# Performance work log

Measured on AMD Instinct MI355X. Metric: run time of the kernel, lower is better.

The kernel has to match this reference:

```python
"""Hybrid bidirectional encoder block with parallel head groups (Hymba-style).

Each layer: RMSNorm -> ONE combined input projection whose columns are split into
  (a) a Fourier head group (4 channel groups of 128): real part of the orthonormal
      2-D DFT over (positions, group channels), then a per-group linear map;
  (b) a differential-attention head group (4 heads): two softmax maps per head with
      T5 relative-position bias, (A1 - lambda*A2) V, per-head RMSNorm, (1 - lambda_init).
Group outputs are concatenated and passed through ONE output projection, added to the
residual. Then RMSNorm -> gated MLP with a centred depthwise conv (width 3) between
the up-projection and the SiLU gate -> residual add. Final RMSNorm.

Input  x: (BATCH, SEQ, D_MODEL) float32
Output  : (BATCH, SEQ, D_MODEL)
"""
import math
import jax, jax.numpy as jnp
from jax import lax

D_MODEL = 1024
BATCH = 4
SEQ = 4096
DEPTH = 1

MIX_WIDTH = D_MODEL
FOURIER_WIDTH = MIX_WIDTH // 2
N_FOURIER_GROUPS = 4
FOURIER_GROUP = FOURIER_WIDTH // N_FOURIER_GROUPS
DIFF_WIDTH = MIX_WIDTH - FOURIER_WIDTH
N_DIFF_HEADS = 4
DIFF_VDIM = DIFF_WIDTH // N_DIFF_HEADS
DIFF_QKDIM = DIFF_VDIM // 2
IN_PROJ_WIDTH = FOURIER_WIDTH + 3 * DIFF_WIDTH
D_FF = 2816
CONV_WIDTH = 3
NUM_BUCKETS = 32
MAX_DISTANCE = 128
Q_BLOCK = 128
EPS = 1e-6


def rms_norm(x, g):
    xf = x.astype(jnp.float32)
    y = xf * lax.rsqrt(jnp.mean(xf * xf, axis=-1, keepdims=True) + EPS)
    return (y * g.astype(jnp.float32)).astype(x.dtype)


def t5_bucket(rel):
    """Bidirectional T5 relative-position bucket; rel = key_pos - query_pos (int32)."""
    half = NUM_BUCKETS // 2
    max_exact = half // 2
    ret = (rel > 0).astype(jnp.int32) * half
    n = jnp.abs(rel)
    nf = jnp.maximum(n, 1).astype(jnp.float32)
    large = max_exact + (jnp.log(nf / max_exact) / math.log(MAX_DISTANCE / max_exact)
                         * (half - max_exact)).astype(jnp.int32)
    large = jnp.minimum(large, half - 1)
    return ret + jnp.where(n < max_exact, n, large)


def fourier_mixer(u, w, b):
    """u: (B,S,FOURIER_WIDTH); w: (G,C,C); b: (G,C)."""
    B, S, _ = u.shape
    ug = u.reshape(B, S, N_FOURIER_GROUPS, FOURIER_GROUP).astype(jnp.float32)
    f = jnp.fft.fftn(ug, axes=(1, 3), norm="ortho").real
    y = jnp.einsum('bsgc,gcd->bsgd', f, w.astype(jnp.float32)) + b.astype(jnp.float32)
    return y.reshape(B, S, FOURIER_WIDTH).astype(u.dtype)


def diff_attention(q, k, v, lam, rel_bias, subln_g, lambda_init):
    """q,k: (B,S,H,2,Dqk); v: (B,S,H,E); lam: scalar; rel_bias: (NUM_BUCKETS,H)."""
    B, S = q.shape[0], q.shape[1]
    nb = S // Q_BLOCK
    scale = DIFF_QKDIM ** -0.5
    qb = jnp.moveaxis(q.reshape(B, nb, Q_BLOCK, N_DIFF_HEADS, 2, DIFF_QKDIM), 1, 0)
    starts = jnp.arange(nb, dtype=jnp.int32) * Q_BLOCK
    kpos = jnp.arange(S, dtype=jnp.int32)

    def block(args):
        qblk, start = args
        qpos = start + jnp.arange(Q_BLOCK, dtype=jnp.int32)
        bucket = t5_bucket(kpos[None, :] - qpos[:, None])
        bias = jnp.moveaxis(rel_bias[bucket].astype(jnp.float32), -1, 0)
        logits = jnp.einsum('bqhmd,bkhmd->bhmqk', qblk, k,
                            preferred_element_type=jnp.float32) * scale
        logits = logits + bias[None, :, None]
        p = jax.nn.softmax(logits, axis=-1)
        a = p[:, :, 0] - lam * p[:, :, 1]
        return jnp.einsum('bhqk,bkhe->bqhe', a.astype(v.dtype), v)

    o = lax.map(block, (qb, starts))
    o = jnp.moveaxis(o, 0, 1).reshape(B, S, N_DIFF_HEADS, DIFF_VDIM)
    o = rms_norm(o, subln_g) * (1.0 - lambda_init)
    return o.reshape(B, S, DIFF_WIDTH)


def conv_ffn(h, w_up, conv_w, conv_b, w_down):
    """h: (B,S,D); w_up: (D,2F); conv_w: (3,2F); conv_b: (2F,); w_down: (F,D)."""
    S = h.shape[1]
    u = h @ w_up
    up = jnp.pad(u, ((0, 0), (1, 1), (0, 0)))
    c = (conv_w[0] * up[:, 0:S] + conv_w[1] * up[:, 1:S + 1]
         + conv_w[2] * up[:, 2:S + 2] + conv_b)
    gate, val = jnp.split(c, 2, axis=-1)
    return (jax.nn.silu(gate) * val) @ w_down


def setup_inputs(seed: int = 0) -> dict:
    key = jax.random.key(seed)
    ks = jax.random.split(key, 20)
    f32 = jnp.float32
    nrm = lambda k, shape, s: jax.random.normal(k, shape, f32) * s
    return {
        "x": nrm(ks[0], (BATCH, SEQ, D_MODEL), 1.0),
        "norm_mix_g": 1.0 + nrm(ks[1], (DEPTH, D_MODEL), 0.01),
        "w_in": nrm(ks[2], (DEPTH, D_MODEL, IN_PROJ_WIDTH), D_MODEL ** -0.5),
        "fourier_w": nrm(ks[3], (DEPTH, N_FOURIER_GROUPS, FOURIER_GROUP, FOURIER_GROUP), FOURIER_GROUP ** -0.5),
        "fourier_b": nrm(ks[4], (DEPTH, N_FOURIER_GROUPS, FOURIER_GROUP), 0.01),
        "lambda_q1": nrm(ks[5], (DEPTH, DIFF_QKDIM), 0.1),
        "lambda_k1": nrm(ks[6], (DEPTH, DIFF_QKDIM), 0.1),
        "lambda_q2": nrm(ks[7], (DEPTH, DIFF_QKDIM), 0.1),
        "lambda_k2": nrm(ks[8], (DEPTH, DIFF_QKDIM), 0.1),
        "subln_g": 1.0 + nrm(ks[9], (DEPTH, DIFF_VDIM), 0.01),
        "rel_bias": nrm(ks[10], (NUM_BUCKETS, N_DIFF_HEADS), 0.5),
        "w_out": nrm(ks[11], (DEPTH, MIX_WIDTH, D_MODEL), MIX_WIDTH ** -0.5),
        "norm_ffn_g": 1.0 + nrm(ks[12], (DEPTH, D_MODEL), 0.01),
        "w_up": nrm(ks[13], (DEPTH, D_MODEL, 2 * D_FF), D_MODEL ** -0.5),
        "conv_w": nrm(ks[14], (DEPTH, CONV_WIDTH, 2 * D_FF), CONV_WIDTH ** -0.5),
        "conv_b": nrm(ks[15], (DEPTH, 2 * D_FF), 0.01),
        "w_down": nrm(ks[16], (DEPTH, D_FF, D_MODEL), D_FF ** -0.5),
        "norm_final_g": 1.0 + nrm(ks[17], (D_MODEL,), 0.01),
    }


def reference(x, norm_mix_g, w_in, fourier_w, fourier_b, lambda_q1, lambda_k1,
              lambda_q2, lambda_k2, subln_g, rel_bias, w_out, norm_ffn_g, w_up,
              conv_w, conv_b, w_down, norm_final_g):
    B, S, _ = x.shape
    for l in range(DEPTH):
        lambda_init = 0.8 - 0.6 * math.exp(-0.3 * l)
        h = rms_norm(x, norm_mix_g[l])
        p = h @ w_in[l]
        pf = p[..., :FOURIER_WIDTH]
        pq = p[..., FOURIER_WIDTH:FOURIER_WIDTH + DIFF_WIDTH]
        pk = p[..., FOURIER_WIDTH + DIFF_WIDTH:FOURIER_WIDTH + 2 * DIFF_WIDTH]
        pv = p[..., FOURIER_WIDTH + 2 * DIFF_WIDTH:]
        y_f = fourier_mixer(pf, fourier_w[l], fourier_b[l])
        q = pq.reshape(B, S, N_DIFF_HEADS, 2, DIFF_QKDIM)
        k = pk.reshape(B, S, N_DIFF_HEADS, 2, DIFF_QKDIM)
        v = pv.reshape(B, S, N_DIFF_HEADS, DIFF_VDIM)
        lam = (jnp.exp(jnp.sum(lambda_q1[l].astype(jnp.float32) * lambda_k1[l].astype(jnp.float32)))
               - jnp.exp(jnp.sum(lambda_q2[l].astype(jnp.float32) * lambda_k2[l].astype(jnp.float32)))
               + lambda_init)
        y_a = diff_attention(q, k, v, lam, rel_bias, subln_g[l], lambda_init)
        x = x + jnp.concatenate([y_f, y_a], axis=-1) @ w_out[l]
        x = x + conv_ffn(rms_norm(x, norm_ffn_g[l]), w_up[l], conv_w[l], conv_b[l], w_down[l])
    return rms_norm(x, norm_final_g)
```

## Files before the change

kernel.hip:

```cpp
#include <hip/hip_runtime.h>
#include <hip/hip_bf16.h>
#include <cstdio>
#include <cstdint>

#ifndef MK_N_LAUNCHES
#define MK_N_LAUNCHES 1
#endif
constexpr int N_PHASES = 10;

constexpr int D = 1024, BATCH = 4, SEQ = 4096, M = BATCH * SEQ, FW = 512, NH = 4, DFF = 2816, NUP = 2 * DFF;
constexpr float EPS = 1e-6f, LOG2E = 1.4426950408889634f;

namespace pg8 {
#define PG8_LAS __attribute__((address_space(3)))
typedef unsigned short bf16_t;
typedef short bf16x8 __attribute__((ext_vector_type(8)));
typedef float f32x4 __attribute__((ext_vector_type(4)));
typedef unsigned u32x4 __attribute__((ext_vector_type(4)));
typedef unsigned u32x2 __attribute__((ext_vector_type(2)));
constexpr int BM = 256, BK = 64, HALF = 128, HTB = HALF * BK * 2, STAGE_BYTES = 8 * HTB, NXCD = 8, WGM = 8;

__host__ __device__ __forceinline__ int lds_byte(int r, int c) { const int st = (r >> 4) * 2 + (c >> 5), rr = r & 15, cc = c & 31, ob = rr * 64 + cc * 2; return st * 1024 + (ob ^ (((ob >> 9) & 1) << 5)); }
__host__ __device__ __forceinline__ void stage_rc(int b, int& R, int& C) { const int st = b / 1024, sb = b % 1024, swz = sb ^ (((sb >> 9) & 1) << 5); R = (st >> 1) * 16 + swz / 64; C = (st & 1) * 32 + (swz % 64) / 2; }
__host__ __device__ __forceinline__ int perm32(int rho) { const int n = rho >> 4, i = rho & 15; return 8 * (i >> 2) + 4 * n + (i & 3); }

struct Unit { int pm, pn; };
struct Gemm { const bf16_t* A; const bf16_t* Bt; int K; size_t tstepA, hstepA, tstepB, hstepB; int pmsh; size_t bpm; };
struct OneUnit { int pm, pn; bool has; __device__ __forceinline__ bool next(int i, Unit& u) const { if (i > 0 || !has) return false; u.pm = pm; u.pn = pn; return true; } };

struct StaticOrder {
    int nM, nN, nwg, G, c;
    __host__ __device__ void init(int nM_, int nN_, int G_, int c_) { nM = nM_; nN = nN_; nwg = nM * nN; G = G_; c = c_; }
    __host__ __device__ bool next(int i, Unit& u) const {
        const long L = (long)i * G + c; if (L >= nwg) return false;
        int wgid = (int)L; { const int q = nwg / NXCD, r = nwg % NXCD, xcd = wgid % NXCD, off = wgid / NXCD; wgid = (xcd < r ? xcd * (q + 1) : r * (q + 1) + (xcd - r) * q) + off; }
        const int nig = WGM * nN, gid = wgid / nig, fm = gid * WGM, gsz = (nM - fm) < WGM ? (nM - fm) : WGM;
        u.pm = fm + ((wgid % nig) % gsz); u.pn = (wgid % nig) / gsz; return true;
    }
};

__device__ __forceinline__ unsigned cvt_pk_bf16(float lo, float hi) { unsigned r; asm volatile("v_cvt_pk_bf16_f32 %0, %1, %2" : "=v"(r) : "v"(lo), "v"(hi)); return r; }


struct EpiQKV {
    static constexpr bool PERM = true, NEEDS_SYNC = false;
    bf16_t* O; size_t split_stride; float scale0;
    __device__ __forceinline__ void operator()(const f32x4 (&acc)[2][2][4][2], const Unit& u, int wr, int wc, int fr, int fq) const {
        const int row0 = u.pm * BM + wr * 64 + fr; int colt = u.pn * BM; bf16_t* base = O;
        const int t = colt / 512; base += (size_t)t * split_stride; colt -= t * 512; const float sc = (t == 0) ? scale0 : 1.f;
        const int col0 = colt + wc * 32 + 8 * fq;
#pragma unroll
        for (int ai = 0; ai < 2; ++ai)
#pragma unroll
            for (int m = 0; m < 4; ++m) { bf16_t* rowp = base + (size_t)(row0 + ai * HALF + m * 16) * 512 + col0;
#pragma unroll
                for (int bj = 0; bj < 2; ++bj) { f32x4 v0 = acc[ai][bj][m][0] * sc, v1 = acc[ai][bj][m][1] * sc;
                    u32x4 w; w.x = cvt_pk_bf16(v0[0], v0[1]); w.y = cvt_pk_bf16(v0[2], v0[3]); w.z = cvt_pk_bf16(v1[0], v1[1]); w.w = cvt_pk_bf16(v1[2], v1[3]);
                    *(u32x4*)(rowp + bj * HALF) = w; } }
    }
};
struct EpiEO {
    static constexpr bool PERM = true, NEEDS_SYNC = false;
    bf16_t* EO;
    __device__ __forceinline__ void operator()(const f32x4 (&acc)[2][2][4][2], const Unit& u, int wr, int wc, int fr, int fq) const {
        const int b = u.pn >> 3, s0 = (u.pn & 7) * 256 + wc * 32 + 8 * fq, part = u.pm >> 1;
#pragma unroll
        for (int ai = 0; ai < 2; ++ai)
#pragma unroll
            for (int m = 0; m < 4; ++m) { const int d = (u.pm & 1) * BM + ai * HALF + wr * 64 + m * 16 + fr;
                bf16_t* rowp = EO + ((size_t)part * 2048 * 2048 + (size_t)(b * 512 + d) * 2048 + s0);
#pragma unroll
                for (int bj = 0; bj < 2; ++bj) { const f32x4 v0 = acc[ai][bj][m][0], v1 = acc[ai][bj][m][1];
                    u32x4 w; w.x = cvt_pk_bf16(v0[0], v0[1]); w.y = cvt_pk_bf16(v0[2], v0[3]); w.z = cvt_pk_bf16(v1[0], v1[1]); w.w = cvt_pk_bf16(v1[2], v1[3]);
                    *(u32x4*)(rowp + bj * HALF) = w; } }
    }
};
struct EpiDFT {
    static constexpr bool PERM = true, NEEDS_SYNC = false;
    bf16_t* YC; const float* fb; const float* u2048;
    __device__ __forceinline__ void operator()(const f32x4 (&acc)[2][2][4][2], const Unit& u, int wr, int wc, int fr, int fq) const {
        const int type = u.pm >> 3, b = u.pn >> 1, d0 = (u.pn & 1) * 256 + wc * 32 + 8 * fq;
        f32x4 bv[2][2], uv[2][2];
#pragma unroll
        for (int bj = 0; bj < 2; ++bj)
#pragma unroll
            for (int n = 0; n < 2; ++n) { bv[bj][n] = type ? (f32x4){0.f, 0.f, 0.f, 0.f} : *(const f32x4*)(fb + d0 + bj * HALF + 4 * n);
                                          uv[bj][n] = type ? (f32x4){0.f, 0.f, 0.f, 0.f} : *(const f32x4*)(u2048 + b * 512 + d0 + bj * HALF + 4 * n); }
        const float sg = type ? -1.f : 1.f;
#pragma unroll
        for (int ai = 0; ai < 2; ++ai)
#pragma unroll
            for (int m = 0; m < 4; ++m) { const int sp = (u.pm & 7) * BM + ai * HALF + wr * 64 + m * 16 + fr; const float par = (sp & 1) ? -1.f : 1.f;
                bf16_t* row1 = YC + ((size_t)(b * 4096 + sp) * 1536 + type * 512 + d0);
                bf16_t* row2 = YC + ((size_t)(b * 4096 + ((4096 - sp) & 4095)) * 1536 + type * 512 + d0);
#pragma unroll
                for (int bj = 0; bj < 2; ++bj) { const f32x4 t0 = acc[ai][bj][m][0], t1 = acc[ai][bj][m][1];
                    const f32x4 c0 = uv[bj][0] * par + bv[bj][0], c1 = uv[bj][1] * par + bv[bj][1];
                    const f32x4 v0 = t0 * sg + c0, v1 = t1 * sg + c1;
                    u32x4 w; w.x = cvt_pk_bf16(v0[0], v0[1]); w.y = cvt_pk_bf16(v0[2], v0[3]); w.z = cvt_pk_bf16(v1[0], v1[1]); w.w = cvt_pk_bf16(v1[2], v1[3]);
                    *(u32x4*)(row1 + bj * HALF) = w;
                    if (sp != 0) { const f32x4 x0 = t0 + c0, x1 = t1 + c1;
                        u32x4 w2; w2.x = cvt_pk_bf16(x0[0], x0[1]); w2.y = cvt_pk_bf16(x0[2], x0[3]); w2.z = cvt_pk_bf16(x1[0], x1[1]); w2.w = cvt_pk_bf16(x1[2], x1[3]);
                        *(u32x4*)(row2 + bj * HALF) = w2; } } }
    }
};
struct EpiResF32 {
    static constexpr bool PERM = false, NEEDS_SYNC = false;
    const float* base; float* out;
    __device__ __forceinline__ void operator()(const f32x4 (&acc)[2][2][4][2], const Unit& u, int wr, int wc, int fr, int fq) const {
        const int row0 = u.pm * BM + wr * 64 + fr, col0 = u.pn * BM + wc * 32 + 4 * fq;
#pragma unroll
        for (int ai = 0; ai < 2; ++ai)
#pragma unroll
            for (int m = 0; m < 4; ++m) { const size_t off = (size_t)(row0 + ai * HALF + m * 16) * 1024 + col0;
#pragma unroll
                for (int bj = 0; bj < 2; ++bj)
#pragma unroll
                    for (int n = 0; n < 2; ++n) { const f32x4 bs = *(const f32x4*)(base + off + bj * HALF + n * 16); *(f32x4*)(out + off + bj * HALF + n * 16) = bs + acc[ai][bj][m][n]; } }
    }
};

__device__ __forceinline__ float dpp_shr1(float old, float src) { return __builtin_bit_cast(float, __builtin_amdgcn_update_dpp(__builtin_bit_cast(int, old), __builtin_bit_cast(int, src), 0x111, 0xf, 0xf, false)); }
__device__ __forceinline__ float dpp_shl1(float old, float src) { return __builtin_bit_cast(float, __builtin_amdgcn_update_dpp(__builtin_bit_cast(int, old), __builtin_bit_cast(int, src), 0x101, 0xf, 0xf, false)); }
__device__ __forceinline__ float dpp_ror1(float src) { return __builtin_bit_cast(float, __builtin_amdgcn_update_dpp(0, __builtin_bit_cast(int, src), 0x121, 0xf, 0xf, false)); }
__device__ __forceinline__ float dpp_rol1(float src) { return __builtin_bit_cast(float, __builtin_amdgcn_update_dpp(0, __builtin_bit_cast(int, src), 0x12F, 0xf, 0xf, false)); }

struct EpiConvAct {
    static constexpr bool PERM = true, NEEDS_SYNC = true;
    bf16_t* ACT; const float* conv_w; const float* conv_b; PG8_LAS float* xch;
    __device__ __forceinline__ void operator()(const f32x4 (&acc)[2][2][4][2], const Unit& u, int wr, int wc, int fr, int fq) const {
        const int tc0 = wc * 32 + 8 * fq;
#pragma unroll
        for (int ai = 0; ai < 2; ++ai) { const int ch = 2 * ai + wr;
#pragma unroll
            for (int bj = 0; bj < 2; ++bj)
#pragma unroll
                for (int n = 0; n < 2; ++n) {
                    if (fr == 0)  *(PG8_LAS f32x4*)(xch + (ch * 2 + 0) * 256 + bj * HALF + tc0 + 4 * n) = acc[ai][bj][0][n];
                    if (fr == 15) *(PG8_LAS f32x4*)(xch + (ch * 2 + 1) * 256 + bj * HALF + tc0 + 4 * n) = acc[ai][bj][3][n]; } }
        asm volatile("s_waitcnt lgkmcnt(0)" ::: "memory"); __builtin_amdgcn_s_barrier(); asm volatile("" ::: "memory");
        const int jg = u.pn * HALF + tc0;
#pragma unroll
        for (int n = 0; n < 2; ++n) {
            f32x4 w0[2], w1[2], w2[2], cb[2];
#pragma unroll
            for (int bj = 0; bj < 2; ++bj) { const int ch = bj * DFF + jg + 4 * n;
                w0[bj] = *(const f32x4*)(conv_w + ch); w1[bj] = *(const f32x4*)(conv_w + NUP + ch); w2[bj] = *(const f32x4*)(conv_w + 2 * NUP + ch); cb[bj] = *(const f32x4*)(conv_b + ch); }
#pragma unroll
            for (int ai = 0; ai < 2; ++ai) { const int ch = 2 * ai + wr;
                f32x4 xup[2], xdn[2];
#pragma unroll
                for (int bj = 0; bj < 2; ++bj) {
                    xup[bj] = *(const PG8_LAS f32x4*)(xch + (((ch + 3) & 3) * 2 + 1) * 256 + bj * HALF + tc0 + 4 * n);
                    xdn[bj] = *(const PG8_LAS f32x4*)(xch + (((ch + 1) & 3) * 2 + 0) * 256 + bj * HALF + tc0 + 4 * n); }
#pragma unroll
                for (int m = 0; m < 4; ++m) {
                    const int tr = ai * HALF + wr * 64 + m * 16 + fr; const int g = u.pm * 254 - 1 + tr;
                    const bool has_up = (g & 4095) != 0, has_dn = (g & 4095) != 4095;
                    float cv[2][4];
#pragma unroll
                    for (int bj = 0; bj < 2; ++bj)
#pragma unroll
                        for (int e = 0; e < 4; ++e) {
                            const float cur = acc[ai][bj][m][n][e];
                            float up, dn;
                            if (m == 0) up = dpp_shr1(xup[bj][e], cur); else up = dpp_shr1(dpp_ror1(acc[ai][bj][m - 1][n][e]), cur);
                            if (m == 3) dn = dpp_shl1(xdn[bj][e], cur); else dn = dpp_shl1(dpp_rol1(acc[ai][bj][m + 1][n][e]), cur);
                            up = has_up ? up : 0.f; dn = has_dn ? dn : 0.f;
                            cv[bj][e] = w0[bj][e] * up + (w1[bj][e] * cur + (w2[bj][e] * dn + cb[bj][e]));
                        }
                    float a[4];
#pragma unroll
                    for (int e = 0; e < 4; ++e) { const float gt = cv[0][e]; const float sg = __builtin_amdgcn_rcpf(1.f + __builtin_amdgcn_exp2f(-LOG2E * gt)); a[e] = gt * sg * cv[1][e]; }
                    u32x2 w; w.x = cvt_pk_bf16(a[0], a[1]); w.y = cvt_pk_bf16(a[2], a[3]);
                    if (tr >= 1 && tr <= 254 && g < M) *(u32x2*)(ACT + (size_t)g * DFF + jg + 4 * n) = w;
                }
            }
        }
        asm volatile("s_waitcnt lgkmcnt(0)" ::: "memory"); __builtin_amdgcn_s_barrier(); asm volatile("" ::: "memory");
    }
};

template <class Epi, class Sched>
__device__ __forceinline__ void gemm_phase(PG8_LAS unsigned char* lds, const Gemm g, const Sched& S, const Epi& E) {
    const int tid = threadIdx.x, wid = __builtin_amdgcn_readfirstlane(tid >> 6), lane = tid & 63, wr = wid >> 2, wc = wid & 3, fr = lane & 15, fq = lane >> 4;
    const int K = g.K, nt = K / BK;
    unsigned voffA[2], voffB[2];
#pragma unroll
    for (int i = 0; i < 2; ++i) { int R, C; stage_rc(tid * 16 + i * 8192, R, C); const int Rb = Epi::PERM ? ((R & ~31) + perm32(R & 31)) : R;
        voffA[i] = (unsigned)(R * K + C) * 2u; voffB[i] = (unsigned)(Rb * K + C) * 2u; }
    const size_t kstep = (size_t)(BK * 2);
    const size_t hsA = g.hstepA, hsB = g.hstepB;
    const unsigned ldsw = (unsigned)wid * 1024u;
    const int aoff = lds_byte(wr * 64 + fr, fq * 8), boff = lds_byte(wc * 32 + fr, fq * 8);
#define PG8_SA(b, h) (((b) * 2 + (h)) * HTB)
#define PG8_SB(b, h) ((4 + (b) * 2 + (h)) * HTB)
#define PG8_STAGE(bufoff, gbase, voff) do { _Pragma("unroll") for (int _i = 0; _i < 2; ++_i) \
        __builtin_amdgcn_global_load_lds((const unsigned*)((const char*)(gbase) + (voff)[_i]), (PG8_LAS unsigned*)(lds + (bufoff) + ldsw + _i * 8192), 16, 0, 0); } while (0)
#define PG8_LDA(dst, b, h) do { _Pragma("unroll") for (int m = 0; m < 4; ++m) _Pragma("unroll") for (int k = 0; k < 2; ++k) dst[m][k] = *(const PG8_LAS bf16x8*)(lds + PG8_SA(b, h) + aoff + m * 2048 + k * 1024); } while (0)
#define PG8_LDB(dst, b, h) do { _Pragma("unroll") for (int n = 0; n < 2; ++n) _Pragma("unroll") for (int k = 0; k < 2; ++k) dst[n][k] = *(const PG8_LAS bf16x8*)(lds + PG8_SB(b, h) + boff + n * 2048 + k * 1024); } while (0)
#define PG8_MMA(ai, bj, At, Bt) do { __builtin_amdgcn_s_setprio(1); _Pragma("unroll") for (int m = 0; m < 4; ++m) _Pragma("unroll") for (int n = 0; n < 2; ++n) _Pragma("unroll") for (int k = 0; k < 2; ++k) \
        acc[ai][bj][m][n] = __builtin_amdgcn_mfma_f32_16x16x32_bf16(Bt[n][k], At[m][k], acc[ai][bj][m][n], 0, 0, 0); __builtin_amdgcn_s_setprio(0); } while (0)
#define PG8_WAIT_V(n) asm volatile("s_waitcnt vmcnt(" #n ")" ::: "memory")
#define PG8_WAIT_L(n) asm volatile("s_waitcnt lgkmcnt(" #n ")" ::: "memory")
#define PG8_BAR __builtin_amdgcn_s_barrier()
#define PG8_SCHED __builtin_amdgcn_sched_barrier(0)
    Unit cur, nxt; int ui = 0;
    if (!S.next(0, cur)) return;
    f32x4 acc[2][2][4][2];
#pragma unroll
    for (int a = 0; a < 2; ++a)
#pragma unroll
        for (int b = 0; b < 2; ++b)
#pragma unroll
            for (int m = 0; m < 4; ++m)
#pragma unroll
                for (int n = 0; n < 2; ++n) acc[a][b][m][n] = (f32x4){0.f, 0.f, 0.f, 0.f};
    bf16x8 At[4][2], B0[2][2], B1[2][2];
    const char* cA = (const char*)g.A + (size_t)cur.pm * g.tstepA; const char* cB = (const char*)g.Bt + (size_t)cur.pn * g.tstepB + (size_t)(cur.pm >> g.pmsh) * g.bpm;
    PG8_STAGE(PG8_SB(0, 0), cB, voffB); PG8_STAGE(PG8_SB(0, 1), cB + hsB, voffB); PG8_STAGE(PG8_SA(0, 0), cA, voffA); PG8_STAGE(PG8_SA(0, 1), cA + hsA, voffA);
    if (wr == 1) PG8_BAR;
    PG8_WAIT_V(2); PG8_BAR;
    PG8_STAGE(PG8_SB(1, 0), cB + kstep, voffB); PG8_STAGE(PG8_SA(1, 0), cA + kstep, voffA); PG8_STAGE(PG8_SB(1, 1), cB + hsB + kstep, voffB);
    PG8_WAIT_V(6); PG8_BAR;
    for (;;) {
        const bool has_next = S.next(ui + 1, nxt);
        const char* nA = has_next ? (const char*)g.A + (size_t)nxt.pm * g.tstepA : cA; const char* nB = has_next ? (const char*)g.Bt + (size_t)nxt.pn * g.tstepB + (size_t)(nxt.pm >> g.pmsh) * g.bpm : cB;
        for (int t = 0; t < nt; t += 2) {
            const bool last = (t == nt - 2);
            const char* a1 = cA + (size_t)(t + 1) * kstep;
            const char* a2 = last ? nA : cA + (size_t)(t + 2) * kstep; const char* b2 = last ? nB : cB + (size_t)(t + 2) * kstep;
            const char* a3 = a2 + kstep; const char* b3 = b2 + kstep;
            PG8_LDB(B0, 0, 0); PG8_LDB(B1, 0, 1); PG8_SCHED; PG8_LDA(At, 0, 0); PG8_STAGE(PG8_SA(1, 1), a1 + hsA, voffA);
            PG8_WAIT_V(8); PG8_WAIT_L(0); PG8_BAR; PG8_MMA(0, 0, At, B0); PG8_MMA(0, 1, At, B1); PG8_BAR; PG8_SCHED;
            PG8_LDA(At, 0, 1); PG8_STAGE(PG8_SB(0, 0), b2, voffB); PG8_STAGE(PG8_SB(0, 1), b2 + hsB, voffB); PG8_STAGE(PG8_SA(0, 0), a2, voffA);
            PG8_WAIT_V(8); PG8_WAIT_L(0); PG8_BAR; PG8_MMA(1, 0, At, B0); PG8_MMA(1, 1, At, B1); PG8_BAR; PG8_SCHED;
            PG8_LDB(B0, 1, 0); PG8_LDB(B1, 1, 1); PG8_SCHED; PG8_LDA(At, 1, 0); PG8_STAGE(PG8_SA(0, 1), a2 + hsA, voffA);
            PG8_WAIT_V(8); PG8_WAIT_L(0); PG8_BAR; PG8_MMA(0, 0, At, B0); PG8_MMA(0, 1, At, B1); PG8_BAR; PG8_SCHED;
            PG8_LDA(At, 1, 1); PG8_STAGE(PG8_SB(1, 0), b3, voffB); PG8_STAGE(PG8_SB(1, 1), b3 + hsB, voffB); PG8_STAGE(PG8_SA(1, 0), a3, voffA);
            PG8_WAIT_V(8); PG8_WAIT_L(0); PG8_BAR; PG8_MMA(1, 0, At, B0); PG8_MMA(1, 1, At, B1); PG8_BAR; PG8_SCHED;
        }
        if (wr == 0) PG8_BAR;
        E(acc, cur, wr, wc, fr, fq);
        if (!has_next) break;
#pragma unroll
        for (int a = 0; a < 2; ++a)
#pragma unroll
            for (int b = 0; b < 2; ++b)
#pragma unroll
                for (int m = 0; m < 4; ++m)
#pragma unroll
                    for (int n = 0; n < 2; ++n) acc[a][b][m][n] = (f32x4){0.f, 0.f, 0.f, 0.f};
        cur = nxt; cA = nA; cB = nB; ++ui;
        if (wr == 1) PG8_BAR;
    }
    PG8_WAIT_V(0);
    PG8_BAR;
#undef PG8_SA
#undef PG8_SB
#undef PG8_STAGE
#undef PG8_LDA
#undef PG8_LDB
#undef PG8_MMA
#undef PG8_WAIT_V
#undef PG8_WAIT_L
#undef PG8_BAR
#undef PG8_SCHED
}
}

namespace att {
using bf16 = __hip_bfloat16;
using bf16x8 = __attribute__((ext_vector_type(8))) short;
using s16x4  = __attribute__((ext_vector_type(4))) short;
using f32x16 = __attribute__((ext_vector_type(16))) float;
using f32x4  = __attribute__((ext_vector_type(4))) float;
using u32x4  = __attribute__((ext_vector_type(4))) unsigned;
constexpr int NW = 8, QBLK = 32, KVBLK = 64, LDK = 512;
constexpr size_t SHM_V = KVBLK * 128 * 2, SHM_K = KVBLK * 128 * 2;
constexpr int OFF_V = 0, OFF_K = 2 * (int)SHM_V, OFF_WS = OFF_K + 2 * (int)SHM_K, OFF_TB = OFF_WS + NW * 64 * 4, OFF_X = OFF_TB + 2304, XS = 132, X_FLOATS = 32 * XS;
constexpr int LDS_BYTES = OFF_X + 4 * X_FLOATS * 4;
constexpr float THRL = 8.f * LOG2E;
#define KSWZ(row, colB) ((row) * 256 + ((colB) ^ (((row) & 7) << 4)))
#define SBAR() __builtin_amdgcn_sched_barrier(0)
__device__ __forceinline__ int crow(int r, int hi) { return (r & 3) + 8 * (r >> 2) + 4 * hi; }
__device__ __forceinline__ unsigned cvtpk(float lo, float hi) { unsigned r; asm volatile("v_cvt_pk_bf16_f32 %0, %1, %2" : "=v"(r) : "v"(lo), "v"(hi)); return r; }
__device__ __forceinline__ int t5_bucket(int rel) {
    const int n = rel < 0 ? -rel : rel; int v;
    if (n < 8) v = n; else if (n < 12) v = 8; else if (n < 16) v = 9; else if (n < 23) v = 10; else if (n < 32) v = 11; else if (n < 46) v = 12; else if (n < 64) v = 13; else if (n < 91) v = 14; else v = 15;
    return (rel > 0 ? 16 : 0) + v;
}
__device__ __forceinline__ void partialSM(f32x16& p0, f32x16& p1, float& m_reg, float& mn, float& alpha) {
  float pmax = p0[0];
#pragma unroll
  for (int r = 1; r < 16; ++r) pmax = fmaxf(pmax, p0[r]);
#pragma unroll
  for (int r = 0; r < 16; ++r) pmax = fmaxf(pmax, p1[r]);
  { auto rr = __builtin_amdgcn_permlane32_swap(__float_as_uint(pmax), __float_as_uint(pmax), false, false);
    pmax = fmaxf(__uint_as_float(rr[0]), __uint_as_float(rr[1])); }
  if (__builtin_expect(__all(pmax - m_reg <= THRL), 1)) { mn = m_reg; alpha = 1.f; }
  else { mn = fmaxf(m_reg, pmax); alpha = __builtin_amdgcn_exp2f(m_reg - mn); m_reg = mn; }
#pragma unroll
  for (int r = 0; r < 16; ++r) p0[r] = p0[r] - mn;
#pragma unroll
  for (int r = 0; r < 16; ++r) p1[r] = p1[r] - mn;
#pragma unroll
  for (int r = 0; r < 16; ++r) p0[r] = __builtin_amdgcn_exp2f(p0[r]);
}
__device__ __forceinline__ void finishSM(f32x16& p0, f32x16& p1, float alpha, float& l_reg, bf16x8& pa0, bf16x8& pa1, bf16x8& pa2, bf16x8& pa3) {
#pragma unroll
  for (int r = 0; r < 16; ++r) p1[r] = __builtin_amdgcn_exp2f(p1[r]);
  float ps = 0;
#pragma unroll
  for (int r = 0; r < 16; ++r) ps += p0[r];
#pragma unroll
  for (int r = 0; r < 16; ++r) ps += p1[r];
  { auto rr = __builtin_amdgcn_permlane32_swap(__float_as_uint(ps), __float_as_uint(ps), false, false);
    ps = __uint_as_float(rr[0]) + __uint_as_float(rr[1]); }
  l_reg = l_reg * alpha + ps;
#define PK4(P, BASE, OUT) do { unsigned a0 = cvtpk(P[BASE + 0], P[BASE + 1]), a1 = cvtpk(P[BASE + 2], P[BASE + 3]);   \
    unsigned b0 = cvtpk(P[BASE + 4], P[BASE + 5]), b1 = cvtpk(P[BASE + 6], P[BASE + 7]);                              \
    auto r0 = __builtin_amdgcn_permlane32_swap(a0, b0, false, false); auto r1 = __builtin_amdgcn_permlane32_swap(a1, b1, false, false); \
    u32x4 w = {r0[0], r1[0], r0[1], r1[1]}; OUT = *reinterpret_cast<bf16x8*>(&w); } while (0)
  PK4(p0, 0, pa0); PK4(p0, 8, pa1); PK4(p1, 0, pa2); PK4(p1, 8, pa3);
#undef PK4
}
__device__ __forceinline__ void qkt(f32x16& p0, f32x16& p1, const bf16* Ks, const bf16x8* qr, int r32, int hi, int mp) {
#pragma unroll
  for (int d0 = 0; d0 < 4; ++d0) { int cb = (mp * 64 + d0 * 16 + hi * 8) * 2;
    bf16x8 b0 = *reinterpret_cast<const bf16x8*>((const char*)Ks + KSWZ(r32, cb));
    bf16x8 b1 = *reinterpret_cast<const bf16x8*>((const char*)Ks + KSWZ(32 + r32, cb));
    p0 = __builtin_amdgcn_mfma_f32_32x32x16_bf16(b0, qr[d0], p0, 0, 0, 0);
    p1 = __builtin_amdgcn_mfma_f32_32x32x16_bf16(b1, qr[d0], p1, 0, 0, 0); }
}
__device__ __forceinline__ void binit(f32x16& p0, f32x16& p1, const float* tb, int j, int qw0  , int qpos, int hi) {
  const int relmin = 64 * j - (qw0 + 31), relmax = 64 * j + 63 - qw0;
  if (relmax <= -128) { const float c = tb[0];
#pragma unroll
    for (int r = 0; r < 16; ++r) { p0[r] = c; p1[r] = c; } }
  else if (relmin >= 128) { const float c = tb[512];
#pragma unroll
    for (int r = 0; r < 16; ++r) { p0[r] = c; p1[r] = c; } }
  else { const float* t = tb + (64 * j - qpos + 256 + 4 * hi);
#pragma unroll
    for (int r = 0; r < 16; ++r) { p0[r] = t[(r & 3) + 8 * (r >> 2)]; p1[r] = t[32 + (r & 3) + 8 * (r >> 2)]; } }
}
__device__ __forceinline__ int v_st(int k, int c) { const int kk = (k & ~0xC) | ((k & 4) << 1) | ((k & 8) >> 1); return ((kk >> 3) * 4 + (c >> 5)) * 512 + ((kk & 7) * 32 + (c & 31)) * 2; }
__device__ __forceinline__ int v_rd_base(int lane) { return ((lane & 3) << 3) | (((lane >> 2) & 3) << 6) | (((lane >> 4) & 1) << 5) | (((lane >> 5) & 1) << 8); }
constexpr int v_rd_off(int d0, int ks, int half) { return d0 * 512 + ks * 4096 + half * 2048; }
template <int OFF> __device__ __forceinline__ s16x4 tr_read(int vb) {
  s16x4 r; asm volatile("ds_read_b64_tr_b16 %0, %1 offset:%2" : "=&v"(r) : "v"(vb), "i"(OFF) : "memory"); return r;
}
template <int D0> __device__ __forceinline__ void pv_one(f32x16& od, int vb, bf16x8 pa0, bf16x8 pa1, bf16x8 pa2, bf16x8 pa3) {
  const s16x4 l0 = tr_read<v_rd_off(D0, 0, 0)>(vb), h0 = tr_read<v_rd_off(D0, 0, 1)>(vb), l1 = tr_read<v_rd_off(D0, 1, 0)>(vb), h1 = tr_read<v_rd_off(D0, 1, 1)>(vb);
  const s16x4 l2 = tr_read<v_rd_off(D0, 2, 0)>(vb), h2 = tr_read<v_rd_off(D0, 2, 1)>(vb), l3 = tr_read<v_rd_off(D0, 3, 0)>(vb), h3 = tr_read<v_rd_off(D0, 3, 1)>(vb);
  asm volatile("s_waitcnt lgkmcnt(0)" ::: "memory"); SBAR();
#define PK(L, H) (bf16x8){L[0], L[1], L[2], L[3], H[0], H[1], H[2], H[3]}
  od = __builtin_amdgcn_mfma_f32_32x32x16_bf16(pa0, PK(l0, h0), od, 0, 0, 0);
  od = __builtin_amdgcn_mfma_f32_32x32x16_bf16(pa1, PK(l1, h1), od, 0, 0, 0);
  od = __builtin_amdgcn_mfma_f32_32x32x16_bf16(pa2, PK(l2, h2), od, 0, 0, 0);
  od = __builtin_amdgcn_mfma_f32_32x32x16_bf16(pa3, PK(l3, h3), od, 0, 0, 0);
#undef PK
}
__device__ __forceinline__ void pv_d0(f32x16* o, int vb, bf16x8 pa0, bf16x8 pa1, bf16x8 pa2, bf16x8 pa3) {
  pv_one<0>(o[0], vb, pa0, pa1, pa2, pa3); pv_one<1>(o[1], vb, pa0, pa1, pa2, pa3); pv_one<2>(o[2], vb, pa0, pa1, pa2, pa3); pv_one<3>(o[3], vb, pa0, pa1, pa2, pa3);
}

__device__ __forceinline__ void attn_unit(int b, int h, int qblk, const bf16* __restrict__ Q, const bf16* __restrict__ K, const bf16* __restrict__ V,
                                          unsigned short* __restrict__ YC, const float* __restrict__ rel_bias, const float* __restrict__ subln_g, float lam, char* lds) {
  const int tid = threadIdx.x, wid = __builtin_amdgcn_readfirstlane(tid >> 6), lane = tid & 63, r32 = lane & 31, hi = lane >> 5;
  const int qg = wid & 3, mp = wid >> 2;
  bf16* V_lds = (bf16*)(lds + OFF_V); bf16* K_lds = (bf16*)(lds + OFF_K);
  float* ws = (float*)(lds + OFF_WS) + wid * 64; float* li_l = ws; float* al_l = ws + 32;
  float* tb = (float*)(lds + OFF_TB);
  for (int i = tid; i < 513; i += 512) tb[i] = rel_bias[t5_bucket(i - 256) * 4 + h] * LOG2E;
  const long tok0 = (long)b * SEQ; const int q0 = qblk * 128, qw0 = q0 + qg * 32, qpos = qw0 + r32;
  float m_reg = -1e30f, l_reg = 0; f32x16 o[4] = {}; bf16x8 qr[4];
  const bf16* Qw = Q + (tok0 + qpos) * LDK + h * 128 + mp * 64 + hi * 8;
#pragma unroll
  for (int d0 = 0; d0 < 4; ++d0) qr[d0] = *reinterpret_cast<const bf16x8*>(Qw + d0 * 16);
  const bf16* Kh = K + tok0 * LDK + h * 128; const bf16* Vh = V + tok0 * LDK + h * 128;
  const int sr = tid >> 4, sc = (tid & 15) * 8, vst0 = v_st(sr, sc), vst1 = v_st(32 + sr, sc);
  const int vb0 = (int)(uintptr_t)V_lds + v_rd_base(lane); const unsigned voff = (unsigned)((sr * LDK + sc) * 2);
  struct { bf16x8 vs0, vs1, ks0, ks1; } sr_[1];
#define SLOAD(i, k0) do { const char* kb_ = (const char*)Kh + (size_t)(k0) * (LDK * 2); const char* vb_ = (const char*)Vh + (size_t)(k0) * (LDK * 2); \
    sr_[i].vs0 = *reinterpret_cast<const bf16x8*>(vb_ + voff); sr_[i].vs1 = *reinterpret_cast<const bf16x8*>(vb_ + 32 * LDK * 2 + voff); \
    sr_[i].ks0 = *reinterpret_cast<const bf16x8*>(kb_ + voff); sr_[i].ks1 = *reinterpret_cast<const bf16x8*>(kb_ + 32 * LDK * 2 + voff); } while (0)
#define SWRITE(bb, i) do { *(bf16x8*)((char*)V_lds + (bb) * SHM_V + vst0) = sr_[i].vs0;          \
    *(bf16x8*)((char*)V_lds + (bb) * SHM_V + vst1) = sr_[i].vs1; int kc = sc * 2;               \
    *(bf16x8*)((char*)K_lds + (bb) * SHM_K + KSWZ(sr, kc)) = sr_[i].ks0;                       \
    *(bf16x8*)((char*)K_lds + (bb) * SHM_K + KSWZ(32 + sr, kc)) = sr_[i].ks1; } while (0)
#define SWAIT() asm volatile("s_waitcnt vmcnt(0)" ::: "memory")
#define RESC(a) do { if (__any((a) < 1.f)) { if (hi == 0) al_l[r32] = (a); asm volatile("s_waitcnt lgkmcnt(0)" ::: "memory"); \
    _Pragma("unroll") for (int d = 0; d < 4; ++d) _Pragma("unroll") for (int r = 0; r < 16; ++r) o[d][r] *= al_l[crow(r, hi)]; } } while (0)
  f32x16 pA0, pA1, pB0, pB1; float mnA, mnB, alA, alB; bf16x8 pa0, pa1, pa2, pa3; constexpr int NT = SEQ / KVBLK;
  constexpr int SE = 0, SO = 0;
  SLOAD(SE, 0); asm volatile("s_waitcnt vmcnt(0)" ::: "memory"); SWRITE(0, SE); __syncthreads();
  binit(pA0, pA1, tb, 0, qw0, qpos, hi);
  qkt(pA0, pA1, K_lds, qr, r32, hi, mp); partialSM(pA0, pA1, m_reg, mnA, alA);
  SLOAD(SO, KVBLK);
  SWAIT(); SWRITE(1, SO); __syncthreads();
  for (int j = 1; j + 1 < NT; j += 2) {
    binit(pB0, pB1, tb, j, qw0, qpos, hi);
    SBAR(); qkt(pB0, pB1, (bf16*)((char*)K_lds + SHM_K), qr, r32, hi, mp);
    finishSM(pA0, pA1, alA, l_reg, pa0, pa1, pa2, pa3); SBAR();
    SLOAD(SO, (j + 1) * KVBLK); SBAR();
    pv_d0(o, vb0, pa0, pa1, pa2, pa3); partialSM(pB0, pB1, m_reg, mnB, alB);
    __syncthreads(); SWAIT(); SWRITE(0, SE);
    RESC(alB); __syncthreads();
    binit(pA0, pA1, tb, j + 1, qw0, qpos, hi);
    SBAR(); qkt(pA0, pA1, K_lds, qr, r32, hi, mp);
    finishSM(pB0, pB1, alB, l_reg, pa0, pa1, pa2, pa3); SBAR();
    SLOAD(SE, (j + 2) * KVBLK); SBAR();
    pv_d0(o, vb0 + (int)SHM_V, pa0, pa1, pa2, pa3); partialSM(pA0, pA1, m_reg, mnA, alA);
    __syncthreads(); SWAIT(); SWRITE(1, SO);
    RESC(alA); __syncthreads();
  }
  binit(pB0, pB1, tb, NT - 1, qw0, qpos, hi);
  SBAR(); qkt(pB0, pB1, (bf16*)((char*)K_lds + SHM_K), qr, r32, hi, mp);
  finishSM(pA0, pA1, alA, l_reg, pa0, pa1, pa2, pa3); SBAR();
  pv_d0(o, vb0, pa0, pa1, pa2, pa3); partialSM(pB0, pB1, m_reg, mnB, alB);
  __syncthreads(); RESC(alB);
  finishSM(pB0, pB1, alB, l_reg, pa0, pa1, pa2, pa3); SBAR();
  pv_d0(o, vb0 + (int)SHM_V, pa0, pa1, pa2, pa3);
  if (hi == 0) li_l[r32] = l_reg; asm volatile("s_waitcnt lgkmcnt(0)" ::: "memory");
  float rli[16]; const float scm = (mp == 0) ? 1.f : lam;
#pragma unroll
  for (int r = 0; r < 16; ++r) rli[r] = scm * __builtin_amdgcn_rcpf(li_l[crow(r, hi)]);
  float* X = (float*)(lds + OFF_X) + qg * X_FLOATS;
  if (mp == 1) {
#pragma unroll
    for (int r = 0; r < 16; ++r)
#pragma unroll
      for (int d0 = 0; d0 < 4; ++d0) X[crow(r, hi) * XS + d0 * 32 + r32] = o[d0][r] * rli[r];
  }
  __syncthreads();
  if (mp == 0) {
#pragma unroll
    for (int r = 0; r < 16; ++r)
#pragma unroll
      for (int d0 = 0; d0 < 4; ++d0) { float* p = &X[crow(r, hi) * XS + d0 * 32 + r32]; *p = o[d0][r] * rli[r] - *p; }
    asm volatile("s_waitcnt lgkmcnt(0)" ::: "memory");
    const int row = lane >> 1, hf = lane & 1;
    f32x4 v[16]; float ss = 0.f;
#pragma unroll
    for (int i = 0; i < 16; ++i) { v[i] = *(const f32x4*)&X[row * XS + hf * 64 + i * 4]; ss += (v[i][0] * v[i][0] + v[i][1] * v[i][1]) + (v[i][2] * v[i][2] + v[i][3] * v[i][3]); }
    ss += __shfl_xor(ss, 1);
    const float rs = 0.8f / sqrtf(ss * (1.f / 128.f) + EPS);
    unsigned short* dst = YC + (size_t)(tok0 + qw0 + row) * 1536 + 1024 + h * 128 + hf * 64;
#pragma unroll
    for (int i = 0; i < 8; ++i) { const f32x4 g0 = *(const f32x4*)(subln_g + hf * 64 + i * 8), g1 = *(const f32x4*)(subln_g + hf * 64 + i * 8 + 4);
      const f32x4 a = v[2 * i] * g0 * rs, c = v[2 * i + 1] * g1 * rs;
      u32x4 w = {cvtpk(a[0], a[1]), cvtpk(a[2], a[3]), cvtpk(c[0], c[1]), cvtpk(c[2], c[3])}; *(u32x4*)(dst + i * 8) = w; }
  }
  __syncthreads();
#undef SLOAD
#undef SWRITE
#undef SWAIT
#undef RESC
}
#undef SBAR
}

constexpr int NWAVES = 8;
constexpr size_t MiB = 1u << 20;
constexpr size_t WS_CTL = 0, CTL_ZERO_BYTES = 64 * 1024;
constexpr size_t WS_G = 1 * MiB;
constexpr size_t WS_U2048 = 1 * MiB + 768 * 1024;
constexpr size_t WS_WQKV = 2 * MiB;
constexpr size_t WS_WF = 5 * MiB;
constexpr size_t WS_WO = 7 * MiB;
constexpr size_t WS_WUP = 10 * MiB;
constexpr size_t WS_WD = 21 * MiB;
constexpr size_t WS_XN = 27 * MiB;
constexpr int XN_ROWS = 1 + M + 129;
constexpr size_t WS_Q = 60 * MiB, WS_K = 76 * MiB, WS_V = 92 * MiB;
constexpr size_t WS_HE = 108 * MiB;
constexpr size_t WS_EO = 140 * MiB;
constexpr size_t WS_DM = 156 * MiB;
constexpr size_t WS_YC = 172 * MiB;
constexpr size_t WS_ACT = 60 * MiB;
constexpr size_t WS_END = 220 * MiB;
static_assert(WS_XN + (size_t)XN_ROWS * 2048 <= WS_Q && WS_ACT + (size_t)M * DFF * 2 <= WS_DM && WS_YC + (size_t)M * 1536 * 2 <= WS_END, "ws map");
constexpr int CW_TMO = 0, CW_BAR = 4096;

constexpr int RING_OFF = 0, RING_BYTES = 131072;
constexpr int XCH_OFF = RING_BYTES;
constexpr int LDSCTL_OFF = 147456, MISC_OFF = LDSCTL_OFF + 320;
constexpr int LDS_BYTES = LDSCTL_OFF + 1024;
static_assert(att::LDS_BYTES <= LDSCTL_OFF && XCH_OFF + 8192 <= LDSCTL_OFF, "LDS map");

#define GAS __attribute__((address_space(1)))
#define LAS __attribute__((address_space(3)))
typedef unsigned short bf16;
typedef unsigned v4u __attribute__((ext_vector_type(4)));
typedef float f32x4 __attribute__((ext_vector_type(4)));
typedef GAS unsigned gu32;
#define RLX_AGENT __ATOMIC_RELAXED, __HIP_MEMORY_SCOPE_AGENT
#define LDS_WAIT() asm volatile("s_waitcnt lgkmcnt(0)" ::: "memory")
#define VM_WAIT() asm volatile("s_waitcnt vmcnt(0)" ::: "memory")
__device__ __forceinline__ unsigned f2bf(float f) { unsigned u = __builtin_bit_cast(unsigned, f); return (u + 0x7fffu + ((u >> 16) & 1u)) >> 16; }
__device__ __forceinline__ unsigned pk2(float lo, float hi) { return f2bf(lo) | (f2bf(hi) << 16); }

#define XB_TMO      128
#define XB_XCNT(j)  (256  + 64 * (j))
#define XB_XSUB(j)  (1280 + 64 * (j))
#define XB_XGEN(j)  (2304 + 64 * (j))
#define XB_TOP      3328
#define XB_TOPGEN   3392
#define XCD_BAR_WORDS 3456
#define XB_SPIN_CAP (1u << 22)
__device__ __forceinline__ unsigned xb_ld(unsigned* p)              { return __hip_atomic_load(p, __ATOMIC_RELAXED, __HIP_MEMORY_SCOPE_AGENT); }
__device__ __forceinline__ unsigned xb_add(unsigned* p, unsigned v) { return __hip_atomic_fetch_add(p, v, __ATOMIC_RELAXED, __HIP_MEMORY_SCOPE_AGENT); }
__device__ __forceinline__ unsigned xb_xcc_id() { return (unsigned)__builtin_amdgcn_s_getreg((3 << 11) | 20) & 0xFu; }
#define XB_SPIN(cond, bar) do { unsigned _sp = 0; while (cond) { __builtin_amdgcn_s_sleep(1); \
    if ((++_sp & 255u) == 0u) { if (xb_ld(&(bar)[XB_TMO])) break; if (_sp > XB_SPIN_CAP) { atomicAdd(&(bar)[XB_TMO], 1u); break; } } } } while (0)
struct XcdBarrier { unsigned* bar; unsigned x; volatile LAS unsigned* st; };
__device__ __forceinline__ XcdBarrier xcd_barrier_post(unsigned* bar, volatile LAS unsigned* st) {
    XcdBarrier b; b.bar = bar; b.x = xb_xcc_id(); b.st = st;
    if (threadIdx.x == 0) (void)xb_add(&bar[XB_XCNT(b.x)], 1u);
    return b;
}
__device__ __forceinline__ void xcd_barrier_complete(unsigned* bar, unsigned x, unsigned& nloc, unsigned& nx) {
    const unsigned G = gridDim.x * gridDim.y * gridDim.z;
    unsigned sum, cnt, mine, sp = 0u;
    for (;;) {
        sum = 0u; cnt = 0u; mine = 0u;
#pragma unroll
        for (unsigned j = 0; j < 16; ++j) { const unsigned c = xb_ld(&bar[XB_XCNT(j)]); sum += c; cnt += (c > 0u) ? 1u : 0u; mine = (j == x) ? c : mine; }
        if (sum == G) break;
        __builtin_amdgcn_s_sleep(1);
        if ((++sp & 255u) == 0u) { if (xb_ld(&bar[XB_TMO])) break; if (sp > XB_SPIN_CAP) { atomicAdd(&bar[XB_TMO], 1u); break; } }
    }
    nloc = mine > 0u ? mine : 1u; nx = cnt > 0u ? cnt : 1u;
}
__device__ __forceinline__ void xcd_barrier(const XcdBarrier& b) {
    asm volatile("s_waitcnt vmcnt(0)" ::: "memory");
    __syncthreads();
    if (threadIdx.x == 0) {
        unsigned* bar = b.bar;
        __builtin_amdgcn_s_waitcnt(0);
        unsigned nloc = b.st[0], nx = b.st[1];
        if (nloc == 0u) { xcd_barrier_complete(bar, b.x, nloc, nx); b.st[0] = nloc; b.st[1] = nx; }
        const unsigned old = xb_add(&bar[XB_XSUB(b.x)], 1u);
        const unsigned gen = old / nloc;
        if (old + 1u == (gen + 1u) * nloc) {
            __builtin_amdgcn_fence(__ATOMIC_RELEASE, "agent");
            asm volatile("s_waitcnt vmcnt(0)" ::: "memory");
            const unsigned og = xb_add(&bar[XB_TOP], 1u);
            const unsigned tg = og / nx;
            if (og + 1u == (tg + 1u) * nx) xb_add(&bar[XB_TOPGEN], 1u);
            else XB_SPIN(xb_ld(&bar[XB_TOPGEN]) == tg, bar);
            __builtin_amdgcn_fence(__ATOMIC_ACQUIRE, "agent");
            xb_add(&bar[XB_XGEN(b.x)], 1u);
            asm volatile("s_waitcnt vmcnt(0)" ::: "memory");
        } else {
            XB_SPIN(xb_ld(&bar[XB_XGEN(b.x)]) == gen, bar);
            __builtin_amdgcn_fence(__ATOMIC_ACQUIRE, "agent");
            asm volatile("s_waitcnt vmcnt(0)" ::: "memory");
        }
    }
    __syncthreads();
}

struct Frame {
    LAS unsigned char* lds;
    volatile LAS unsigned* MISC;
    gu32* ctl;
    int tid, lane, wave, vcu, G;
};
__device__ __forceinline__ float wave_sum(float v) {
#pragma unroll
    for (int o = 1; o < 64; o <<= 1) v += __shfl_xor(v, o);
    return v;
}
__device__ __forceinline__ void p0_transpose_item(const float* W, int ldw, bf16* WT, int ldt, LAS float* scr, int kb, int nb, int lane) {
    const int k0 = 64 * kb, n0 = 32 * nb;
#pragma unroll 8
    for (int i = 0; i < 32; ++i) { const int kk = 2 * i + (lane >> 5); scr[kk * 33 + (lane & 31)] = W[(size_t)(k0 + kk) * ldw + n0 + (lane & 31)]; }
    LDS_WAIT(); asm volatile("" ::: "memory");
    const int c = lane & 7;
#pragma unroll
    for (int j = 0; j < 4; ++j) { const int n = (lane >> 3) + 8 * j; const LAS float* s = scr + (8 * c) * 33 + n;
        v4u o; o.x = pk2(s[0 * 33], s[1 * 33]); o.y = pk2(s[2 * 33], s[3 * 33]); o.z = pk2(s[4 * 33], s[5 * 33]); o.w = pk2(s[6 * 33], s[7 * 33]);
        *(GAS v4u*)(WT + (size_t)(n0 + n) * ldt + k0 + 8 * c) = o; }
    LDS_WAIT(); asm volatile("" ::: "memory");
}
__device__ __forceinline__ void rms_row_to_bf16(int lane, const float* xrow, const float* g, bf16* orow) {
    const GAS f32x4* xr = (const GAS f32x4*)xrow + lane; const GAS f32x4* gr = (const GAS f32x4*)g + lane;
    f32x4 v[4]; float s = 0.f;
#pragma unroll
    for (int j = 0; j < 4; ++j) { v[j] = xr[64 * j]; s += (v[j].x * v[j].x + v[j].y * v[j].y) + (v[j].z * v[j].z + v[j].w * v[j].w); }
    const float rstd = 1.f / sqrtf(wave_sum(s) * (1.f / D) + EPS);
    GAS unsigned long long* o8 = (GAS unsigned long long*)orow + lane;
#pragma unroll
    for (int j = 0; j < 4; ++j) { const f32x4 gg = gr[64 * j];
        o8[64 * j] = (unsigned long long)pk2(v[j].x * rstd * gg.x, v[j].y * rstd * gg.y) | ((unsigned long long)pk2(v[j].z * rstd * gg.z, v[j].w * rstd * gg.w) << 32); }
}
__device__ __forceinline__ void rms_row_f32(int lane, const float* xrow, const float* g, float* orow) {
    const GAS f32x4* xr = (const GAS f32x4*)xrow + lane; const GAS f32x4* gr = (const GAS f32x4*)g + lane;
    f32x4 v[4]; float s = 0.f;
#pragma unroll
    for (int j = 0; j < 4; ++j) { v[j] = xr[64 * j]; s += (v[j].x * v[j].x + v[j].y * v[j].y) + (v[j].z * v[j].z + v[j].w * v[j].w); }
    const float rstd = 1.f / sqrtf(wave_sum(s) * (1.f / D) + EPS);
    GAS f32x4* o = (GAS f32x4*)orow + lane;
#pragma unroll
    for (int j = 0; j < 4; ++j) o[64 * j] = v[j] * rstd * gr[64 * j];
}

struct Args { const float* in[18]; float* out; unsigned char* ws; int ph_lo, ph_hi, li, pad; };

__global__ void __launch_bounds__(NWAVES * 64, 2) enc_fwd(Args args) {
    extern __shared__ __attribute__((aligned(16))) unsigned char lds[];
    Frame F;
    F.lds = (LAS unsigned char*)lds;
    F.MISC = (volatile LAS unsigned*)(F.lds + MISC_OFF);
    F.tid = threadIdx.x; F.lane = F.tid & 63; F.wave = __builtin_amdgcn_readfirstlane(F.tid >> 6);
    F.G = gridDim.x; { const int bx = blockIdx.x; F.vcu = (F.G % 8 == 0) ? (bx % 8) * (F.G / 8) + bx / 8 : bx; }
    unsigned char* ws = args.ws;
    F.ctl = (gu32*)(ws + WS_CTL);
    const float* x = args.in[0]; const float* norm_mix_g = args.in[1]; const float* w_in = args.in[2]; const float* fourier_w = args.in[3]; const float* fourier_b = args.in[4];
    const float* lq1 = args.in[5]; const float* lk1 = args.in[6]; const float* lq2 = args.in[7]; const float* lk2 = args.in[8]; const float* subln_g = args.in[9];
    const float* rel_bias = args.in[10]; const float* w_out = args.in[11]; const float* norm_ffn_g = args.in[12]; const float* w_up = args.in[13];
    const float* conv_w = args.in[14]; const float* conv_b = args.in[15]; const float* w_down = args.in[16]; const float* norm_final_g = args.in[17];
    float* out = args.out;
    float* Gt = (float*)(ws + WS_G); float* U2048 = (float*)(ws + WS_U2048);
    bf16* Wqkv_t = (bf16*)(ws + WS_WQKV); bf16* Wf_t = (bf16*)(ws + WS_WF); bf16* Wo_t = (bf16*)(ws + WS_WO); bf16* Wup_t = (bf16*)(ws + WS_WUP); bf16* Wd_t = (bf16*)(ws + WS_WD);
    bf16* XN = (bf16*)(ws + WS_XN); bf16* Qb = (bf16*)(ws + WS_Q); bf16* Kb = (bf16*)(ws + WS_K); bf16* Vb = (bf16*)(ws + WS_V);
    bf16* HE = (bf16*)(ws + WS_HE); bf16* EO = (bf16*)(ws + WS_EO); bf16* DM = (bf16*)(ws + WS_DM); bf16* YC = (bf16*)(ws + WS_YC); bf16* ACT = (bf16*)(ws + WS_ACT);

    for (int u = F.tid; u < (LDS_BYTES - LDSCTL_OFF) / 4; u += NWAVES * 64) ((LAS unsigned*)(F.lds + LDSCTL_OFF))[u] = 0u;
    __syncthreads();
    XcdBarrier bar; bar.bar = (unsigned*)(F.ctl + CW_BAR); bar.x = 0; bar.st = nullptr;
    if (MK_N_LAUNCHES == 1) bar = xcd_barrier_post((unsigned*)(F.ctl + CW_BAR), F.MISC + 8);
#define GRID_BAR() do { if (MK_N_LAUNCHES == 1) xcd_barrier(bar); } while (0)
    const int lo = args.ph_lo, hi = args.ph_hi;
#ifndef PH_MASK
#define PH_MASK 0x3ff
#endif
#define IN(k) (((PH_MASK >> (k)) & 1) && lo <= (k) && (k) < hi)
#define BOTH(k) (IN(k) && IN((k) + 1))
#ifndef PROBE_DUP
#define PROBE_DUP -1
#endif
#define REP(k) for (int rep_ = 0; rep_ < ((PROBE_DUP == (k)) ? 2 : 1); ++rep_)
    const int gw = F.vcu * NWAVES + F.wave, NGW = F.G * NWAVES;
    const int gt = blockIdx.x * (NWAVES * 64) + F.tid, NGT = F.G * NWAVES * 64;

    if (IN(0)) { REP(0) {
        { LAS float* ct = (LAS float*)(F.lds + RING_OFF);
          __syncthreads();
          if (F.tid < 128) ct[F.tid] = cospif((float)F.tid * (1.f / 64.f));
          __syncthreads();
          for (int idx = gt; idx < 2 * 4 * 128 * 128; idx += NGT) {
              const int d = idx & 127, c = (idx >> 7) & 127, g = (idx >> 14) & 3, part = idx >> 16;
              const float* wg = fourier_w + (size_t)g * 16384 + d; float s = 0.f;
              for (int cp = 0; cp < 128; ++cp) { const int mm = (c * cp) & 127; const float t = part == 0 ? ct[mm] : ct[(mm - 32) & 127]; s += t * wg[cp * 128]; }
              Gt[idx] = s * 0.08838834764831845f;
          }
          __syncthreads(); }
        { LAS float* scr = (LAS float*)(F.lds + RING_OFF + F.wave * 16384);
          constexpr int I_QKV = 16 * 48, I_O = 3 * 8 * 32, I_UP = 16 * 176, I_D = 44 * 32, NITEMS = I_QKV + I_O + I_UP + I_D;
          for (int it = gw; it < NITEMS; it += NGW) {
              int r = it;
              if (r < I_QKV) { p0_transpose_item(w_in + 512, 2048, Wqkv_t, 1024, scr, r / 48, r % 48, F.lane); continue; } r -= I_QKV;
              if (r < I_O) { const int blk = r / 256, q = r % 256;
                  p0_transpose_item(w_out + (size_t)(blk == 2 ? 512 : 0) * 1024, 1024, Wo_t + blk * 512, 1536, scr, q / 32, q % 32, F.lane); continue; } r -= I_O;
              if (r < I_UP) { p0_transpose_item(w_up, NUP, Wup_t, 1024, scr, r / 176, r % 176, F.lane); continue; } r -= I_UP;
              p0_transpose_item(w_down, 1024, Wd_t, DFF, scr, r / 32, r % 32, F.lane);
          } }
        for (int it = gw; it < 4 * 2048; it += NGW) {
            const int b = it >> 11, s = it & 2047; const int r1 = b * SEQ + s, r2 = b * SEQ + (s == 0 ? 2048 : SEQ - s);
            const GAS f32x4* x1 = (const GAS f32x4*)(x + (size_t)r1 * D) + F.lane; const GAS f32x4* x2 = (const GAS f32x4*)(x + (size_t)r2 * D) + F.lane;
            const GAS f32x4* gr = (const GAS f32x4*)norm_mix_g + F.lane;
            f32x4 v1[4], v2[4]; float s1 = 0.f, s2 = 0.f;
#pragma unroll
            for (int j = 0; j < 4; ++j) { v1[j] = x1[64 * j]; v2[j] = x2[64 * j];
                s1 += (v1[j].x * v1[j].x + v1[j].y * v1[j].y) + (v1[j].z * v1[j].z + v1[j].w * v1[j].w); s2 += (v2[j].x * v2[j].x + v2[j].y * v2[j].y) + (v2[j].z * v2[j].z + v2[j].w * v2[j].w); }
            const float rs1 = 1.f / sqrtf(wave_sum(s1) * (1.f / D) + EPS), rs2 = 1.f / sqrtf(wave_sum(s2) * (1.f / D) + EPS);
            GAS unsigned long long* o1 = (GAS unsigned long long*)(XN + (size_t)(r1 + 1) * D) + F.lane; GAS unsigned long long* o2 = (GAS unsigned long long*)(XN + (size_t)(r2 + 1) * D) + F.lane;
            GAS unsigned long long* oe = (GAS unsigned long long*)(HE + (size_t)(b * 2048 + s) * D) + F.lane; GAS unsigned long long* oo = (GAS unsigned long long*)(HE + (size_t)(8192 + b * 2048 + s) * D) + F.lane;
#pragma unroll
            for (int j = 0; j < 4; ++j) { const f32x4 gg = gr[64 * j]; const f32x4 a = v1[j] * rs1 * gg, c = v2[j] * rs2 * gg;
                o1[64 * j] = (unsigned long long)pk2(a.x, a.y) | ((unsigned long long)pk2(a.z, a.w) << 32);
                o2[64 * j] = (unsigned long long)pk2(c.x, c.y) | ((unsigned long long)pk2(c.z, c.w) << 32);
                const f32x4 e = (s == 0) ? a : a + c, o = (s == 0) ? (f32x4){0.f, 0.f, 0.f, 0.f} : a - c;
                oe[64 * j] = (unsigned long long)pk2(e.x, e.y) | ((unsigned long long)pk2(e.z, e.w) << 32);
                oo[64 * j] = (unsigned long long)pk2(o.x, o.y) | ((unsigned long long)pk2(o.z, o.w) << 32); }
        }
        for (int idx = gt; idx < 130 * 128; idx += NGT) { const int r = idx >> 7, c = idx & 127; const int row = (r == 0) ? 0 : (M + r);
            *(GAS v4u*)(XN + (size_t)row * D + c * 8) = (v4u){0u, 0u, 0u, 0u}; }
        { __syncthreads();
          LAS float* ct = (LAS float*)(F.lds + RING_OFF);
          for (int i = F.tid; i < 4096; i += NWAVES * 64) ct[i] = cospif((float)i * (1.f / 2048.f)) * (1.f / 64.f);
          __syncthreads();
          for (int idx = gt; idx < 2 * 2048 * 256; idx += NGT) {
              const int type = idx >> 19, sp = (idx >> 8) & 2047, s0 = (idx & 255) * 8;
              float v[8];
#pragma unroll
              for (int e = 0; e < 8; ++e) v[e] = ct[(sp * (s0 + e) - type * 1024) & 4095];
              *(GAS v4u*)(DM + (size_t)type * 2048 * 2048 + (size_t)sp * 2048 + s0) = (v4u){pk2(v[0], v[1]), pk2(v[2], v[3]), pk2(v[4], v[5]), pk2(v[6], v[7])};
          }
          __syncthreads(); } }
        if (BOTH(0)) GRID_BAR();
    }
    if (IN(1)) {
        LAS float* wl = (LAS float*)(F.lds + RING_OFF);
        for (int item = blockIdx.x; item < 128; item += F.G) {
            const int part = item >> 6, g = (item >> 4) & 3, kb = item & 15;
            __syncthreads();
            for (int i = F.tid; i < 64 * 32; i += NWAVES * 64) { const int kk = i >> 5, c4 = (i & 31) * 4;
                *(LAS f32x4*)(wl + kk * 128 + c4) = *(const f32x4*)(w_in + (size_t)(kb * 64 + kk) * 2048 + g * 128 + c4); }
            __syncthreads();
            const int d = F.tid & 127, kq = F.tid >> 7;
            const float* Gp = Gt + (size_t)(part * 4 + g) * 16384 + d;
            float acc[16];
#pragma unroll
            for (int j = 0; j < 16; ++j) acc[j] = 0.f;
            for (int c4 = 0; c4 < 128; c4 += 4) {
                const float g0 = Gp[(c4 + 0) * 128], g1 = Gp[(c4 + 1) * 128], g2 = Gp[(c4 + 2) * 128], g3 = Gp[(c4 + 3) * 128];
#pragma unroll
                for (int j = 0; j < 16; ++j) { const f32x4 w = *(const LAS f32x4*)(wl + (kq * 16 + j) * 128 + c4); acc[j] += (w.x * g0 + w.y * g1) + (w.z * g2 + w.w * g3); }
            }
            bf16* dst = Wf_t + (size_t)(part * 512 + g * 128 + d) * 1024 + kb * 64 + kq * 16;
            *(GAS v4u*)(dst) = (v4u){pk2(acc[0], acc[1]), pk2(acc[2], acc[3]), pk2(acc[4], acc[5]), pk2(acc[6], acc[7])};
            *(GAS v4u*)(dst + 8) = (v4u){pk2(acc[8], acc[9]), pk2(acc[10], acc[11]), pk2(acc[12], acc[13]), pk2(acc[14], acc[15])};
        }
        __syncthreads();
        if (BOTH(1)) GRID_BAR();
    }
    if (IN(2)) {
        { pg8::Gemm g{XN + D, Wqkv_t, D, (size_t)256 * D * 2, (size_t)128 * D * 2, (size_t)256 * D * 2, (size_t)128 * D * 2, 0, 0};
          pg8::StaticOrder S; S.init(M / 256, 1536 / 256, F.G, (int)blockIdx.x);
          pg8::EpiQKV E{Qb, (size_t)(WS_K - WS_Q) / 2, 0.125f * LOG2E};
          pg8::gemm_phase<pg8::EpiQKV, pg8::StaticOrder>(F.lds + RING_OFF, g, S, E); }
        {
          pg8::Gemm g{Wf_t, HE, D, (size_t)256 * D * 2, (size_t)128 * D * 2, (size_t)256 * D * 2, (size_t)128 * D * 2, 1, (size_t)8192 * D * 2};
          pg8::StaticOrder S; S.init(4, 32, F.G, (int)blockIdx.x);
          pg8::EpiEO E{EO};
          pg8::gemm_phase<pg8::EpiEO, pg8::StaticOrder>(F.lds + RING_OFF, g, S, E); }
        for (int it = gw; it < 4 * 512; it += NGW) { const int b = it >> 9, d = it & 511;
            const v4u wa = *(const GAS v4u*)(Wf_t + (size_t)d * D + F.lane * 16), wb = *(const GAS v4u*)(Wf_t + (size_t)d * D + F.lane * 16 + 8);
            const v4u xa = *(const GAS v4u*)(XN + (size_t)(b * SEQ + 2048 + 1) * D + F.lane * 16), xb = *(const GAS v4u*)(XN + (size_t)(b * SEQ + 2048 + 1) * D + F.lane * 16 + 8);
            float sacc = 0.f;
#pragma unroll
            for (int e = 0; e < 4; ++e) { sacc += __uint_as_float(wa[e] << 16) * __uint_as_float(xa[e] << 16) + __uint_as_float(wa[e] & 0xffff0000u) * __uint_as_float(xa[e] & 0xffff0000u);
                                          sacc += __uint_as_float(wb[e] << 16) * __uint_as_float(xb[e] << 16) + __uint_as_float(wb[e] & 0xffff0000u) * __uint_as_float(xb[e] & 0xffff0000u); }
            sacc = wave_sum(sacc);
            if (F.lane == 0) U2048[it] = sacc * (1.f / 64.f); }
        if (BOTH(2)) GRID_BAR();
    }
    if (IN(3)) {
        for (int it = gw; it < 4 * 512; it += NGW) { const int b = it >> 9, d = it & 511; const bf16* er = EO + (size_t)it * 2048 + F.lane * 8;
            float sacc = 0.f;
#pragma unroll
            for (int i = 0; i < 4; ++i) { const v4u w = *(const GAS v4u*)(er + i * 512);
#pragma unroll
                for (int e = 0; e < 4; ++e) sacc += __uint_as_float(w[e] << 16) - __uint_as_float(w[e] & 0xffff0000u); }
            sacc = wave_sum(sacc);
            if (F.lane == 0) { YC[(size_t)(b * SEQ + 2048) * 1536 + d] = (bf16)f2bf(sacc * (1.f / 64.f) + U2048[it] + fourier_b[d]); YC[(size_t)(b * SEQ + 2048) * 1536 + 512 + d] = 0; } }
        REP(4) { const int di = F.vcu >> 1;
          pg8::Gemm g{DM, EO, 2048, (size_t)256 * 2048 * 2, (size_t)128 * 2048 * 2, (size_t)256 * 2048 * 2, (size_t)128 * 2048 * 2, 3, (size_t)2048 * 2048 * 2};
          pg8::OneUnit S{di >> 3, di & 7, (F.vcu & 1) == 0 && di < 128};
          pg8::EpiDFT E{YC, fourier_b, U2048};
          pg8::gemm_phase<pg8::EpiDFT, pg8::OneUnit>(F.lds + RING_OFF, g, S, E); }
        float lam;
        { const float a = lq1[F.lane] * lk1[F.lane], c = lq2[F.lane] * lk2[F.lane]; lam = expf(wave_sum(a)) - expf(wave_sum(c)) + 0.2f; }
        REP(3) for (int uix = F.vcu; uix < 512; uix += F.G) {
            const int grp = uix / 32, qblk = uix % 32; const int b = grp >> 2, h = grp & 3;
            att::attn_unit(b, h, qblk, (const att::bf16*)Qb, (const att::bf16*)Kb, (const att::bf16*)Vb, YC, rel_bias, subln_g, lam, (char*)lds);
        }
        if (IN(3) && IN(5)) GRID_BAR();
    }
    if (IN(5)) {
        pg8::Gemm g{YC, Wo_t, 1536, (size_t)256 * 1536 * 2, (size_t)128 * 1536 * 2, (size_t)256 * 1536 * 2, (size_t)128 * 1536 * 2, 0, 0};
        pg8::StaticOrder S; S.init(M / 256, D / 256, F.G, (int)blockIdx.x);
        pg8::EpiResF32 E{x, out};
        pg8::gemm_phase<pg8::EpiResF32, pg8::StaticOrder>(F.lds + RING_OFF, g, S, E);
        if (BOTH(5)) GRID_BAR();
    }
    if (IN(6)) {
        for (int m = gw; m < M; m += NGW) rms_row_to_bf16(F.lane, out + (size_t)m * D, norm_ffn_g, XN + (size_t)(m + 1) * D);
        if (BOTH(6)) GRID_BAR();
    }
    if (IN(7)) {
        pg8::Gemm g{XN, Wup_t, D, (size_t)254 * D * 2, (size_t)128 * D * 2, (size_t)128 * D * 2, (size_t)DFF * D * 2, 0, 0};
        pg8::StaticOrder S; S.init(65, 22, F.G, (int)blockIdx.x);
        pg8::EpiConvAct E{ACT, conv_w, conv_b, (LAS float*)(F.lds + XCH_OFF)};
        REP(7) pg8::gemm_phase<pg8::EpiConvAct, pg8::StaticOrder>(F.lds + RING_OFF, g, S, E);
        if (BOTH(7)) GRID_BAR();
    }
    if (IN(8)) {
        pg8::Gemm g{ACT, Wd_t, DFF, (size_t)256 * DFF * 2, (size_t)128 * DFF * 2, (size_t)256 * DFF * 2, (size_t)128 * DFF * 2, 0, 0};
        pg8::StaticOrder S; S.init(M / 256, D / 256, F.G, (int)blockIdx.x);
        pg8::EpiResF32 E{out, out};
        pg8::gemm_phase<pg8::EpiResF32, pg8::StaticOrder>(F.lds + RING_OFF, g, S, E);
        if (BOTH(8)) GRID_BAR();
    }
    if (IN(9)) {
        for (int m = gw; m < M; m += NGW) rms_row_f32(F.lane, out + (size_t)m * D, norm_final_g, out + (size_t)m * D);
    }
#undef IN
#undef BOTH
}

extern "C" void kernel_launch(void* const* d_in, const int* in_sizes, int n_in, void* d_out, int out_size, void* d_ws, size_t ws_size, hipStream_t stream) {
    static int grid = 0;
    if (grid == 0) {
        if (n_in != 18 || in_sizes[0] != M * D || out_size != M * D || ws_size < WS_END) { fprintf(stderr, "kernel_launch: unexpected shapes (n_in %d, in0 %d, out %d, ws %zu)\n", n_in, n_in > 0 ? in_sizes[0] : -1, out_size, ws_size); grid = -1; return; }
        int dev = 0, cus = 0, per_cu = 0;
        if (hipGetDevice(&dev) != hipSuccess || hipDeviceGetAttribute(&cus, hipDeviceAttributeMultiprocessorCount, dev) != hipSuccess) { grid = -1; return; }
        if (hipFuncSetAttribute((const void*)enc_fwd, hipFuncAttributeMaxDynamicSharedMemorySize, LDS_BYTES) != hipSuccess) { fprintf(stderr, "kernel_launch: hipFuncSetAttribute failed\n"); grid = -1; return; }
        if (hipOccupancyMaxActiveBlocksPerMultiprocessor(&per_cu, (const void*)enc_fwd, NWAVES * 64, LDS_BYTES) != hipSuccess || per_cu < 1) { fprintf(stderr, "kernel_launch: occupancy query says %d blocks per CU\n", per_cu); }
        (void)hipGetLastError();
        grid = cus;
    }
    if (grid < 0) return;
    (void)hipMemsetAsync((char*)d_ws + WS_CTL, 0, CTL_ZERO_BYTES, stream);
    Args a{};
    for (int i = 0; i < 18; ++i) a.in[i] = (const float*)d_in[i];
    a.out = (float*)d_out; a.ws = (unsigned char*)d_ws;
    if (MK_N_LAUNCHES == 1) {
        a.ph_lo = 0; a.ph_hi = N_PHASES; a.li = 0;
        hipLaunchKernelGGL(enc_fwd, dim3(grid), dim3(NWAVES * 64), LDS_BYTES, stream, a);
    } else {
        for (int li = 0; li < N_PHASES; ++li) { a.ph_lo = li; a.ph_hi = li + 1; a.li = li;
            hipLaunchKernelGGL(enc_fwd, dim3(grid), dim3(NWAVES * 64), LDS_BYTES, stream, a); }
    }
}
```

Before: 906.0 us.

## Add max-free attention path using key-norm bounds with DMA-pipelined K/V ring

The QKV epilogue now atomically accumulates per-token, per-half-head squared key norms. A new attention routine uses these norms, together with the query norms and the bias magnitude, to bound the logits. When the bound is safe it skips the online-softmax running max and its rescaling, using a fixed offset that changes only between far-left, near and far-right bias regions. It streams K/V through a three-slot LDS ring with global_load_lds DMA and overlaps the exp/pack work with MFMA. If the bound is unsafe it falls back to a simplified non-pipelined version of the original kernel; the extra cost is the atomics and the norm buffer zeroing.

```diff
diff --git a/kernel.hip b/kernel.hip
--- a/kernel.hip
+++ b/kernel.hip
@@ -44,7 +44,7 @@
 
 struct EpiQKV {
     static constexpr bool PERM = true, NEEDS_SYNC = false;
-    bf16_t* O; size_t split_stride; float scale0;
+    bf16_t* O; size_t split_stride; float scale0; float* knorm2;
     __device__ __forceinline__ void operator()(const f32x4 (&acc)[2][2][4][2], const Unit& u, int wr, int wc, int fr, int fq) const {
         const int row0 = u.pm * BM + wr * 64 + fr; int colt = u.pn * BM; bf16_t* base = O;
         const int t = colt / 512; base += (size_t)t * split_stride; colt -= t * 512; const float sc = (t == 0) ? scale0 : 1.f;
@@ -57,6 +57,17 @@
                 for (int bj = 0; bj < 2; ++bj) { f32x4 v0 = acc[ai][bj][m][0] * sc, v1 = acc[ai][bj][m][1] * sc;
                     u32x4 w; w.x = cvt_pk_bf16(v0[0], v0[1]); w.y = cvt_pk_bf16(v0[2], v0[3]); w.z = cvt_pk_bf16(v1[0], v1[1]); w.w = cvt_pk_bf16(v1[2], v1[3]);
                     *(u32x4*)(rowp + bj * HALF) = w; } }
+        if (t == 1) {
+#pragma unroll
+            for (int ai = 0; ai < 2; ++ai)
+#pragma unroll
+                for (int m = 0; m < 4; ++m)
+#pragma unroll
+                    for (int bj = 0; bj < 2; ++bj) { const f32x4 a = acc[ai][bj][m][0], c = acc[ai][bj][m][1];
+                        float q = (a[0] * a[0] + a[1] * a[1]) + (a[2] * a[2] + a[3] * a[3]) + (c[0] * c[0] + c[1] * c[1]) + (c[2] * c[2] + c[3] * c[3]);
+                        q += __shfl_xor(q, 16); q += __shfl_xor(q, 32);
+                        if (fq == 0) atomicAdd(knorm2 + (size_t)(row0 + ai * HALF + m * 16) * 8 + ((colt >> 7) + bj) * 2 + (wc >> 1), q); }
+        }
     }
 };
 struct EpiEO {
@@ -278,8 +289,11 @@
 using u32x4  = __attribute__((ext_vector_type(4))) unsigned;
 constexpr int NW = 8, QBLK = 32, KVBLK = 64, LDK = 512;
 constexpr size_t SHM_V = KVBLK * 128 * 2, SHM_K = KVBLK * 128 * 2;
-constexpr int OFF_V = 0, OFF_K = 2 * (int)SHM_V, OFF_WS = OFF_K + 2 * (int)SHM_K, OFF_TB = OFF_WS + NW * 64 * 4, OFF_X = OFF_TB + 2304, XS = 132, X_FLOATS = 32 * XS;
-constexpr int LDS_BYTES = OFF_X + 4 * X_FLOATS * 4;
+constexpr int OFF_V = 0, OFF_K = 2 * (int)SHM_V;
+constexpr int OFF_K2 = 0, OFF_V3 = 2 * (int)SHM_K;
+constexpr int OFF_WS = 6 * (int)SHM_K, OFF_TB = OFF_WS + NW * 64 * 4, OFF_X = 0  , XS = 132, X_FLOATS = 32 * XS;
+constexpr int LDS_BYTES = OFF_TB + 2304;
+static_assert(4 * X_FLOATS * 4 <= OFF_WS, "X overlay");
 constexpr float THRL = 8.f * LOG2E;
 #define KSWZ(row, colB) ((row) * 256 + ((colB) ^ (((row) & 7) << 4)))
 #define SBAR() __builtin_amdgcn_sched_barrier(0)
@@ -382,47 +396,28 @@
   const bf16* Kh = K + tok0 * LDK + h * 128; const bf16* Vh = V + tok0 * LDK + h * 128;
   const int sr = tid >> 4, sc = (tid & 15) * 8, vst0 = v_st(sr, sc), vst1 = v_st(32 + sr, sc);
   const int vb0 = (int)(uintptr_t)V_lds + v_rd_base(lane); const unsigned voff = (unsigned)((sr * LDK + sc) * 2);
-  struct { bf16x8 vs0, vs1, ks0, ks1; } sr_[1];
-#define SLOAD(i, k0) do { const char* kb_ = (const char*)Kh + (size_t)(k0) * (LDK * 2); const char* vb_ = (const char*)Vh + (size_t)(k0) * (LDK * 2); \
-    sr_[i].vs0 = *reinterpret_cast<const bf16x8*>(vb_ + voff); sr_[i].vs1 = *reinterpret_cast<const bf16x8*>(vb_ + 32 * LDK * 2 + voff); \
-    sr_[i].ks0 = *reinterpret_cast<const bf16x8*>(kb_ + voff); sr_[i].ks1 = *reinterpret_cast<const bf16x8*>(kb_ + 32 * LDK * 2 + voff); } while (0)
-#define SWRITE(bb, i) do { *(bf16x8*)((char*)V_lds + (bb) * SHM_V + vst0) = sr_[i].vs0;          \
-    *(bf16x8*)((char*)V_lds + (bb) * SHM_V + vst1) = sr_[i].vs1; int kc = sc * 2;               \
-    *(bf16x8*)((char*)K_lds + (bb) * SHM_K + KSWZ(sr, kc)) = sr_[i].ks0;                       \
-    *(bf16x8*)((char*)K_lds + (bb) * SHM_K + KSWZ(32 + sr, kc)) = sr_[i].ks1; } while (0)
-#define SWAIT() asm volatile("s_waitcnt vmcnt(0)" ::: "memory")
-#define RESC(a) do { if (__any((a) < 1.f)) { if (hi == 0) al_l[r32] = (a); asm volatile("s_waitcnt lgkmcnt(0)" ::: "memory"); \
-    _Pragma("unroll") for (int d = 0; d < 4; ++d) _Pragma("unroll") for (int r = 0; r < 16; ++r) o[d][r] *= al_l[crow(r, hi)]; } } while (0)
-  f32x16 pA0, pA1, pB0, pB1; float mnA, mnB, alA, alB; bf16x8 pa0, pa1, pa2, pa3; constexpr int NT = SEQ / KVBLK;
-  constexpr int SE = 0, SO = 0;
-  SLOAD(SE, 0); asm volatile("s_waitcnt vmcnt(0)" ::: "memory"); SWRITE(0, SE); __syncthreads();
-  binit(pA0, pA1, tb, 0, qw0, qpos, hi);
-  qkt(pA0, pA1, K_lds, qr, r32, hi, mp); partialSM(pA0, pA1, m_reg, mnA, alA);
-  SLOAD(SO, KVBLK);
-  SWAIT(); SWRITE(1, SO); __syncthreads();
-  for (int j = 1; j + 1 < NT; j += 2) {
-    binit(pB0, pB1, tb, j, qw0, qpos, hi);
-    SBAR(); qkt(pB0, pB1, (bf16*)((char*)K_lds + SHM_K), qr, r32, hi, mp);
-    finishSM(pA0, pA1, alA, l_reg, pa0, pa1, pa2, pa3); SBAR();
-    SLOAD(SO, (j + 1) * KVBLK); SBAR();
-    pv_d0(o, vb0, pa0, pa1, pa2, pa3); partialSM(pB0, pB1, m_reg, mnB, alB);
-    __syncthreads(); SWAIT(); SWRITE(0, SE);
-    RESC(alB); __syncthreads();
-    binit(pA0, pA1, tb, j + 1, qw0, qpos, hi);
-    SBAR(); qkt(pA0, pA1, K_lds, qr, r32, hi, mp);
-    finishSM(pB0, pB1, alB, l_reg, pa0, pa1, pa2, pa3); SBAR();
-    SLOAD(SE, (j + 2) * KVBLK); SBAR();
-    pv_d0(o, vb0 + (int)SHM_V, pa0, pa1, pa2, pa3); partialSM(pA0, pA1, m_reg, mnA, alA);
-    __syncthreads(); SWAIT(); SWRITE(1, SO);
-    RESC(alA); __syncthreads();
+  constexpr int NT = SEQ / KVBLK;
+  for (int j = 0; j < NT; ++j) {
+    { const char* kb_ = (const char*)Kh + (size_t)(j * KVBLK) * (LDK * 2); const char* vb_ = (const char*)Vh + (size_t)(j * KVBLK) * (LDK * 2);
+      const bf16x8 vs0 = *reinterpret_cast<const bf16x8*>(vb_ + voff), vs1 = *reinterpret_cast<const bf16x8*>(vb_ + 32 * LDK * 2 + voff);
+      const bf16x8 ks0 = *reinterpret_cast<const bf16x8*>(kb_ + voff), ks1 = *reinterpret_cast<const bf16x8*>(kb_ + 32 * LDK * 2 + voff);
+      __syncthreads();
+      *(bf16x8*)((char*)V_lds + vst0) = vs0; *(bf16x8*)((char*)V_lds + vst1) = vs1; const int kc = sc * 2;
+      *(bf16x8*)((char*)K_lds + KSWZ(sr, kc)) = ks0; *(bf16x8*)((char*)K_lds + KSWZ(32 + sr, kc)) = ks1;
+      __syncthreads(); }
+    f32x16 p0, p1; float mn, alpha; bf16x8 pa0, pa1, pa2, pa3;
+    binit(p0, p1, tb, j, qw0, qpos, hi);
+    qkt(p0, p1, K_lds, qr, r32, hi, mp);
+    partialSM(p0, p1, m_reg, mn, alpha);
+    finishSM(p0, p1, alpha, l_reg, pa0, pa1, pa2, pa3);
+    if (__any(alpha < 1.f)) { if (hi == 0) al_l[r32] = alpha; asm volatile("s_waitcnt lgkmcnt(0)" ::: "memory");
+#pragma unroll
+      for (int d = 0; d < 4; ++d)
+#pragma unroll
+        for (int r = 0; r < 16; ++r) o[d][r] *= al_l[crow(r, hi)]; }
+    pv_d0(o, vb0, pa0, pa1, pa2, pa3);
   }
-  binit(pB0, pB1, tb, NT - 1, qw0, qpos, hi);
-  SBAR(); qkt(pB0, pB1, (bf16*)((char*)K_lds + SHM_K), qr, r32, hi, mp);
-  finishSM(pA0, pA1, alA, l_reg, pa0, pa1, pa2, pa3); SBAR();
-  pv_d0(o, vb0, pa0, pa1, pa2, pa3); partialSM(pB0, pB1, m_reg, mnB, alB);
-  __syncthreads(); RESC(alB);
-  finishSM(pB0, pB1, alB, l_reg, pa0, pa1, pa2, pa3); SBAR();
-  pv_d0(o, vb0 + (int)SHM_V, pa0, pa1, pa2, pa3);
+  __syncthreads();
   if (hi == 0) li_l[r32] = l_reg; asm volatile("s_waitcnt lgkmcnt(0)" ::: "memory");
   float rli[16]; const float scm = (mp == 0) ? 1.f : lam;
 #pragma unroll
@@ -454,11 +449,232 @@
       u32x4 w = {cvtpk(a[0], a[1]), cvtpk(a[2], a[3]), cvtpk(c[0], c[1]), cvtpk(c[2], c[3])}; *(u32x4*)(dst + i * 8) = w; }
   }
   __syncthreads();
-#undef SLOAD
-#undef SWRITE
-#undef SWAIT
-#undef RESC
-}
+}
+typedef __attribute__((address_space(3))) unsigned char lds_u8;
+constexpr int NSLOT = 3, SLOTB = 16384;
+constexpr int L3_K = 0, L3_V = NSLOT * SLOTB, L3_END = 2 * NSLOT * SLOTB;
+static_assert(L3_END <= OFF_WS, "rings below the per-wave scratch");
+typedef __attribute__((address_space(3))) const char* lds_cptr;
+typedef short v4i16_t __attribute__((ext_vector_type(4)));
+__device__ __forceinline__ void glds16(const void* gsrc, unsigned lds_dst) { unsigned keep;
+  asm volatile("s_mov_b32 %0, m0\n\ts_mov_b32 m0, %2\n\ts_nop 0\n\tglobal_load_lds_dwordx4 %1, off\n\ts_mov_b32 m0, %0" : "=&s"(keep) : "v"(gsrc), "s"(lds_dst) : "memory"); }
+__device__ __forceinline__ unsigned cvtpk_s(float lo, float hi) { typedef float f32x2_t __attribute__((ext_vector_type(2))); typedef __bf16 bf16x2_t __attribute__((ext_vector_type(2)));
+  f32x2_t v = {lo, hi}; bf16x2_t b = __builtin_convertvector(v, bf16x2_t); return __builtin_bit_cast(unsigned, b); }
+__device__ __forceinline__ s16x4 vtr(lds_cptr p) { return __builtin_bit_cast(s16x4, __builtin_amdgcn_ds_read_tr16_b64_v4i16((__attribute__((address_space(3))) v4i16_t*)p)); }
+#define WAIT_BAR(N) asm volatile("s_waitcnt vmcnt(" #N ") lgkmcnt(0)\n\ts_barrier" ::: "memory")
+
+__device__ __forceinline__ bool attn_unit_v3(int b, int h, int qblk, const bf16* __restrict__ Q, const bf16* __restrict__ K, const bf16* __restrict__ V,
+                                             unsigned short* __restrict__ YC, const float* __restrict__ rel_bias, const float* __restrict__ subln_g, const float* __restrict__ knorm2, float lam, lds_u8* lds) {
+  const int tid = threadIdx.x, wid = __builtin_amdgcn_readfirstlane(tid >> 6), lane = tid & 63, r32 = lane & 31, hi = lane >> 5;
+  const int qg = wid & 3, mp = wid >> 2;
+  typedef __attribute__((address_space(3))) float lds_f32;
+  lds_f32* wsf = (lds_f32*)(lds + OFF_WS) + wid * 64;
+  lds_f32* tb = (lds_f32*)(lds + OFF_TB);
+  const long tok0 = (long)b * SEQ; const int q0 = qblk * 128, qw0 = q0 + qg * 32, qpos = qw0 + r32;
+  float bmax = 0.f;
+#pragma unroll 8
+  for (int i = 0; i < 32; ++i) bmax = fmaxf(bmax, fabsf(rel_bias[i * 4 + h]));
+  bmax *= LOG2E;
+  for (int i = tid; i < 513; i += 512) tb[i] = rel_bias[t5_bucket(i - 256) * 4 + h] * LOG2E;
+  { float k0 = 0.f, k1 = 0.f;
+#pragma unroll
+    for (int i = 0; i < 8; ++i) { const float* kn = knorm2 + (size_t)(tok0 + tid + i * 512) * 8 + h * 2; k0 = fmaxf(k0, kn[0]); k1 = fmaxf(k1, kn[1]); }
+#pragma unroll
+    for (int o = 1; o < 64; o <<= 1) { k0 = fmaxf(k0, __shfl_xor(k0, o)); k1 = fmaxf(k1, __shfl_xor(k1, o)); }
+    if (lane == 0) { wsf[0] = k0; wsf[1] = k1; } }
+  bf16x8 qr[4];
+  const bf16* Qw = Q + (tok0 + qpos) * LDK + h * 128 + mp * 64 + hi * 8;
+#pragma unroll
+  for (int d0 = 0; d0 < 4; ++d0) qr[d0] = *reinterpret_cast<const bf16x8*>(Qw + d0 * 16);
+  float qn2 = 0.f;
+#pragma unroll
+  for (int d0 = 0; d0 < 4; ++d0)
+#pragma unroll
+    for (int e = 0; e < 8; ++e) { const float f = __uint_as_float(((unsigned)(unsigned short)qr[d0][e]) << 16); qn2 += f * f; }
+  { auto rr = __builtin_amdgcn_permlane32_swap(__float_as_uint(qn2), __float_as_uint(qn2), false, false); qn2 = __uint_as_float(rr[0]) + __uint_as_float(rr[1]); }
+  asm volatile("s_waitcnt vmcnt(0) lgkmcnt(0)\n\ts_barrier" ::: "memory");
+  float kmax2 = 0.f;
+#pragma unroll
+  for (int w = 0; w < 8; ++w) kmax2 = fmaxf(kmax2, ((lds_f32*)(lds + OFF_WS))[w * 64 + mp]);
+  const float qk = sqrtf(qn2 * kmax2) * 1.01f;
+  if (__syncthreads_or(qk + bmax > 60.f)) return false;
+  const bf16* Kh = K + tok0 * LDK + h * 128; const bf16* Vh = V + tok0 * LDK + h * 128;
+  const unsigned lds0 = (unsigned)(uintptr_t)lds;
+  const bf16* ksrc = Kh + (long)lane * LDK + wid * 8;
+  const bf16* vsrc = Vh + (long)(16 * (wid & 3) + (lane >> 2)) * LDK + (wid >> 2) * 32 + (lane & 3) * 8;
+  const unsigned kdst = lds0 + L3_K + wid * 1024, vdst = lds0 + L3_V + wid * 1024;
+#define DMA_K(t, slot) do { glds16(ksrc + (long)(t) * KVBLK * LDK, (unsigned)__builtin_amdgcn_readfirstlane(kdst + (slot))); \
+                            glds16(ksrc + (long)(t) * KVBLK * LDK + 64, (unsigned)__builtin_amdgcn_readfirstlane(kdst + (slot) + 8192)); } while (0)
+#define DMA_V(t, slot) do { glds16(vsrc + (long)(t) * KVBLK * LDK, (unsigned)__builtin_amdgcn_readfirstlane(vdst + (slot))); \
+                            glds16(vsrc + (long)(t) * KVBLK * LDK + 64, (unsigned)__builtin_amdgcn_readfirstlane(vdst + (slot) + 8192)); } while (0)
+  const lds_cptr shm3 = (lds_cptr)lds;
+  const lds_cptr kp0 = shm3 + L3_K + mp * 8192 + hi * 1024 + r32 * 16;
+  const lds_cptr vp0 = shm3 + L3_V + ((lane >> 4) & 1) * 32 + (lane & 3) * 8 + (4 * hi + ((lane & 15) >> 2)) * 64;
+  constexpr int NT = SEQ / KVBLK;
+  DMA_K(0, 0); DMA_V(0, 0); DMA_K(1, SLOTB); DMA_K(2, 2 * SLOTB);
+  const float cL = tb[0], cR = tb[512];
+#define KIND(j) ((64 * (j) + 63 - qw0 <= -128) ? 0 : ((64 * (j) - (qw0 + 31) >= 128) ? 2 : 1))
+  int state = KIND(0);
+  float l_reg = 0.f; f32x16 o[4]; o[0] = f32x16{}; o[1] = f32x16{}; o[2] = f32x16{}; o[3] = f32x16{};
+  f32x16 pA0, pA1, pB0, pB1; bf16x8 kfA[8], kfB[8];
+  const f32x16 Z = {};
+#define KLOAD8(KF, kp) do { _Pragma("unroll") for (int d_ = 0; d_ < 4; ++d_) { KF[2 * d_] = *(const __attribute__((address_space(3))) bf16x8*)((kp) + d_ * 2048); KF[2 * d_ + 1] = *(const __attribute__((address_space(3))) bf16x8*)((kp) + d_ * 2048 + 512); } } while (0)
+#define NEARFIX(P0, P1, j) do { if (KIND(j) == 1) { int ln_ = lane; asm volatile("" : "+v"(ln_)); const lds_f32* t_ = tb + (64 * (j) - (qw0 + (ln_ & 31)) + 256 + 4 * (ln_ >> 5)); \
+      _Pragma("unroll") for (int r = 0; r < 16; ++r) { P0[r] += t_[(r & 3) + 8 * (r >> 2)]; P1[r] += t_[32 + (r & 3) + 8 * (r >> 2)]; } } } while (0)
+#define RESCALE(PY0, PY1, j) do { const int kind_ = KIND(j); if (kind_ != state) { \
+    const float f2_ = (state == 0 ? cL : 0.f) - (kind_ == 2 ? cR : 0.f); const float f_ = __builtin_amdgcn_exp2f(f2_); state = kind_; l_reg *= f_; \
+    _Pragma("unroll") for (int d = 0; d < 4; ++d) _Pragma("unroll") for (int r = 0; r < 16; ++r) o[d][r] *= f_; \
+    _Pragma("unroll") for (int r = 0; r < 16; ++r) { PY0[r] *= f_; PY1[r] *= f_; } } } while (0)
+  int sl_prev = 0, sl_cur = 0, sl_next = SLOTB;
+#define ROT() do { sl_prev = sl_cur; sl_cur = sl_next; sl_next = (sl_next == (NSLOT - 1) * SLOTB) ? 0 : sl_next + SLOTB; } while (0)
+  WAIT_BAR(6);
+  KLOAD8(kfA, kp0);
+#pragma unroll
+  for (int d0 = 0; d0 < 4; ++d0) {
+    if (d0 == 0) { pA0 = __builtin_amdgcn_mfma_f32_32x32x16_bf16(kfA[0], qr[0], Z, 0, 0, 0); pA1 = __builtin_amdgcn_mfma_f32_32x32x16_bf16(kfA[1], qr[0], Z, 0, 0, 0); }
+    else { pA0 = __builtin_amdgcn_mfma_f32_32x32x16_bf16(kfA[2 * d0], qr[d0], pA0, 0, 0, 0); pA1 = __builtin_amdgcn_mfma_f32_32x32x16_bf16(kfA[2 * d0 + 1], qr[d0], pA1, 0, 0, 0); } }
+  NEARFIX(pA0, pA1, 0);
+#pragma unroll
+  for (int r = 0; r < 16; ++r) { pA0[r] = __builtin_amdgcn_exp2f(pA0[r]); pA1[r] = __builtin_amdgcn_exp2f(pA1[r]); }
+  WAIT_BAR(0);
+  DMA_K(3, 0); DMA_V(1, SLOTB);
+  ROT();
+  KLOAD8(kfB, kp0 + sl_cur);
+  WAIT_BAR(4);
+  s16x4 vlo[8], vhi[8], wlo[8], whi[8]; u32x4 pw0, pw1, pw2, pw3;
+#define PKW(P, B) cvtpk_s(P[B], P[B + 1])
+#define PAF(k) __builtin_bit_cast(bf16x8, pw##k)
+#define VFR(i) (bf16x8){vlo[i][0], vlo[i][1], vlo[i][2], vlo[i][3], vhi[i][0], vhi[i][1], vhi[i][2], vhi[i][3]}
+#define WFR(i) (bf16x8){wlo[i][0], wlo[i][1], wlo[i][2], wlo[i][3], whi[i][0], whi[i][1], whi[i][2], whi[i][3]}
+#define PIN(x) asm volatile("" : "+v"(x))
+#define MF(acc, a, b) acc = __builtin_amdgcn_mfma_f32_32x32x16_bf16(a, b, acc, 0, 0, 0)
+#define EX(v) __builtin_amdgcn_exp2f(v)
+#define GAPA(MFS, A0, A1, A2, A3, W0, W1, PW) do { MFS; sacc += A0; sacc += A1; sacc += A2; sacc += A3; PIN(sacc); W0; W1; PIN(PW); SBAR(); } while (0)
+#define GAPB(MFS, X, B) do { MFS; X[B] = EX(X[B]); X[B + 1] = EX(X[B + 1]); PIN(X); SBAR(); } while (0)
+#define VRD(i) do { vlo[i] = vtr(vp_ + (((i) >> 2) * 4096 + ((i) & 3) * 1024)); vhi[i] = vtr(vp_ + (((i) >> 2) * 4096 + ((i) & 3) * 1024 + 512)); } while (0)
+#define WRD(i) do { wlo[i] = vtr(vp_ + ((2 + ((i) >> 2)) * 4096 + ((i) & 3) * 1024)); whi[i] = vtr(vp_ + ((2 + ((i) >> 2)) * 4096 + ((i) & 3) * 1024 + 512)); } while (0)
+#define KRD(G, KN, j) do { if (G) { KN[2 * (j)] = *(const __attribute__((address_space(3))) bf16x8*)(kp0 + sl_next + (j) * 2048); KN[2 * (j) + 1] = *(const __attribute__((address_space(3))) bf16x8*)(kp0 + sl_next + (j) * 2048 + 512); } } while (0)
+#define STEP(C0, C1, P0, P1, KC, KN, t, GK, GV, GL) do { RESCALE(P0, P1, t); SBAR(); \
+    const lds_cptr vp_ = vp0 + sl_prev; \
+    VRD(0); SBAR(); float sacc = (P0[0] + P0[1]); \
+    GAPA(C0 = __builtin_amdgcn_mfma_f32_32x32x16_bf16(KC[0], qr[0], Z, 0, 0, 0), P0[2], P0[3], P0[4], P0[5],     pw0[0] = PKW(P0, 0), pw0[1] = PKW(P0, 2), pw0); \
+    VRD(4); SBAR(); GAPA(C1 = __builtin_amdgcn_mfma_f32_32x32x16_bf16(KC[1], qr[0], Z, 0, 0, 0), P0[6], P0[7], P0[8], P0[9],     pw0[2] = PKW(P0, 4), pw0[3] = PKW(P0, 6), pw0); \
+    VRD(1); SBAR(); GAPA(MF(C0, KC[2], qr[1]), P0[10], P0[11], P0[12], P0[13], pw1[0] = PKW(P0, 8), pw1[1] = PKW(P0, 10), pw1); \
+    VRD(5); SBAR(); GAPA(MF(C1, KC[3], qr[1]), P0[14], P0[15], P1[0], P1[1],   pw1[2] = PKW(P0, 12), pw1[3] = PKW(P0, 14), pw1); \
+    VRD(2); SBAR(); GAPA(MF(C0, KC[4], qr[2]), P1[2], P1[3], P1[4], P1[5],     pw2[0] = PKW(P1, 0), pw2[1] = PKW(P1, 2), pw2); \
+    VRD(6); SBAR(); GAPA(MF(C1, KC[5], qr[2]), P1[6], P1[7], P1[8], P1[9],     pw2[2] = PKW(P1, 4), pw2[3] = PKW(P1, 6), pw2); \
+    VRD(3); SBAR(); GAPA(MF(C0, KC[6], qr[3]), P1[10], P1[11], P1[12], P1[13], pw3[0] = PKW(P1, 8), pw3[1] = PKW(P1, 10), pw3); \
+    VRD(7); SBAR(); GAPA(MF(C1, KC[7], qr[3]), P1[14], P1[15], 0.f, 0.f,       pw3[2] = PKW(P1, 12), pw3[3] = PKW(P1, 14), pw3); \
+    l_reg += sacc; \
+    if (GK) { DMA_K((t) + 3, sl_cur); } if (GV) { DMA_V((t) + 1, sl_next); } \
+    NEARFIX(C0, C1, t); \
+    SBAR(); \
+    WRD(0); SBAR(); GAPB(MF(o[0], PAF(0), VFR(0)), C0, 0); \
+    WRD(4); SBAR(); GAPB(MF(o[1], PAF(0), VFR(4)), C0, 2); \
+    WRD(1); SBAR(); GAPB(MF(o[0], PAF(1), VFR(1)), C0, 4); \
+    WRD(5); SBAR(); GAPB(MF(o[1], PAF(1), VFR(5)), C0, 6); \
+    WRD(2); SBAR(); GAPB(MF(o[0], PAF(2), VFR(2)), C0, 8); \
+    WRD(6); SBAR(); GAPB(MF(o[1], PAF(2), VFR(6)), C0, 10); \
+    WRD(3); SBAR(); GAPB(MF(o[0], PAF(3), VFR(3)), C0, 12); \
+    WRD(7); SBAR(); GAPB(MF(o[1], PAF(3), VFR(7)), C0, 14); \
+    KRD(GL, KN, 0); SBAR(); GAPB(MF(o[2], PAF(0), WFR(0)), C1, 0); \
+    GAPB(MF(o[3], PAF(0), WFR(4)), C1, 2); \
+    KRD(GL, KN, 1); SBAR(); GAPB(MF(o[2], PAF(1), WFR(1)), C1, 4); \
+    GAPB(MF(o[3], PAF(1), WFR(5)), C1, 6); \
+    KRD(GL, KN, 2); SBAR(); GAPB(MF(o[2], PAF(2), WFR(2)), C1, 8); \
+    GAPB(MF(o[3], PAF(2), WFR(6)), C1, 10); \
+    KRD(GL, KN, 3); SBAR(); GAPB(MF(o[2], PAF(3), WFR(3)), C1, 12); \
+    GAPB(MF(o[3], PAF(3), WFR(7)), C1, 14); \
+    } while (0)
+#define ENDW(tt) do { if ((tt) + 3 < NT) { WAIT_BAR(4); } else if ((tt) + 2 < NT) { WAIT_BAR(2); } else { WAIT_BAR(0); } } while (0)
+  int t = 1;
+  for (; t + 5 < NT; t += 2) {
+    STEP(pB0, pB1, pA0, pA1, kfB, kfA, t, true, true, true);     WAIT_BAR(4); ROT();
+    STEP(pA0, pA1, pB0, pB1, kfA, kfB, t + 1, true, true, true); WAIT_BAR(4); ROT();
+  }
+  for (; t + 1 < NT; t += 2) {
+    STEP(pB0, pB1, pA0, pA1, kfB, kfA, t, (t + 3 < NT), (t + 1 < NT), (t + 1 < NT));         ENDW(t);     ROT();
+    STEP(pA0, pA1, pB0, pB1, kfA, kfB, t + 1, (t + 4 < NT), (t + 2 < NT), (t + 2 < NT));     ENDW(t + 1); ROT();
+  }
+  STEP(pB0, pB1, pA0, pA1, kfB, kfA, NT - 1, false, false, false);
+  { float sacc = 0.f;
+#pragma unroll
+    for (int r = 0; r < 16; ++r) sacc += pB0[r];
+#pragma unroll
+    for (int r = 0; r < 16; ++r) sacc += pB1[r];
+    l_reg += sacc;
+    pw0 = (u32x4){PKW(pB0, 0), PKW(pB0, 2), PKW(pB0, 4), PKW(pB0, 6)}; pw1 = (u32x4){PKW(pB0, 8), PKW(pB0, 10), PKW(pB0, 12), PKW(pB0, 14)};
+    pw2 = (u32x4){PKW(pB1, 0), PKW(pB1, 2), PKW(pB1, 4), PKW(pB1, 6)}; pw3 = (u32x4){PKW(pB1, 8), PKW(pB1, 10), PKW(pB1, 12), PKW(pB1, 14)};
+    SBAR();
+    const lds_cptr vp_ = vp0 + sl_cur;
+#pragma unroll
+    for (int cb = 0; cb < 4; ++cb) { s16x4 lo[4], hh[4];
+#pragma unroll
+      for (int ks = 0; ks < 4; ++ks) { lo[ks] = vtr(vp_ + cb * 4096 + ks * 1024); hh[ks] = vtr(vp_ + cb * 4096 + ks * 1024 + 512); }
+#define PKV(k) (bf16x8){lo[k][0], lo[k][1], lo[k][2], lo[k][3], hh[k][0], hh[k][1], hh[k][2], hh[k][3]}
+      MF(o[cb], PAF(0), PKV(0)); MF(o[cb], PAF(1), PKV(1)); MF(o[cb], PAF(2), PKV(2)); MF(o[cb], PAF(3), PKV(3));
+#undef PKV
+    } }
+  asm volatile("s_waitcnt vmcnt(0) lgkmcnt(0)\n\ts_barrier" ::: "memory");
+  int lane_e = lane; asm volatile("" : "+v"(lane_e));
+  const int r32e = lane_e & 31, hie = lane_e >> 5;
+  float ls = l_reg;
+  { auto rr = __builtin_amdgcn_permlane32_swap(__float_as_uint(ls), __float_as_uint(ls), false, false); ls = __uint_as_float(rr[0]) + __uint_as_float(rr[1]); }
+  if (hie == 0) wsf[r32e] = ls; asm volatile("s_waitcnt lgkmcnt(0)" ::: "memory");
+  float rli[16]; const float scm = (mp == 0) ? 1.f : lam;
+#pragma unroll
+  for (int r = 0; r < 16; ++r) rli[r] = scm * __builtin_amdgcn_rcpf(wsf[crow(r, hie)]);
+  lds_f32* X = (lds_f32*)(lds + OFF_X) + qg * X_FLOATS;
+  if (mp == 1) {
+#pragma unroll
+    for (int r = 0; r < 16; ++r)
+#pragma unroll
+      for (int d0 = 0; d0 < 4; ++d0) X[crow(r, hie) * XS + d0 * 32 + r32e] = o[d0][r] * rli[r];
+  }
+  asm volatile("s_waitcnt lgkmcnt(0)\n\ts_barrier" ::: "memory");
+  if (mp == 0) {
+#pragma unroll
+    for (int r = 0; r < 16; ++r)
+#pragma unroll
+      for (int d0 = 0; d0 < 4; ++d0) { lds_f32* p = &X[crow(r, hie) * XS + d0 * 32 + r32e]; *p = o[d0][r] * rli[r] - *p; }
+    asm volatile("s_waitcnt lgkmcnt(0)" ::: "memory");
+    const int row = lane_e >> 1, hf = lane_e & 1;
+    f32x4 v[16]; float ss = 0.f;
+#pragma unroll
+    for (int i = 0; i < 16; ++i) { v[i] = *(const __attribute__((address_space(3))) f32x4*)&X[row * XS + hf * 64 + i * 4]; ss += (v[i][0] * v[i][0] + v[i][1] * v[i][1]) + (v[i][2] * v[i][2] + v[i][3] * v[i][3]); }
+    ss += __shfl_xor(ss, 1);
+    const float rs = 0.8f / sqrtf(ss * (1.f / 128.f) + EPS);
+    unsigned short* dst = YC + (size_t)(tok0 + qw0 + row) * 1536 + 1024 + h * 128 + hf * 64;
+#pragma unroll
+    for (int i = 0; i < 8; ++i) { const f32x4 g0 = *(const f32x4*)(subln_g + hf * 64 + i * 8), g1 = *(const f32x4*)(subln_g + hf * 64 + i * 8 + 4);
+      const f32x4 a = v[2 * i] * g0 * rs, c = v[2 * i + 1] * g1 * rs;
+      u32x4 w = {cvtpk(a[0], a[1]), cvtpk(a[2], a[3]), cvtpk(c[0], c[1]), cvtpk(c[2], c[3])}; *(u32x4*)(dst + i * 8) = w; }
+  }
+  asm volatile("s_waitcnt vmcnt(0) lgkmcnt(0)\n\ts_barrier" ::: "memory");
+  return true;
+#undef DMA_K
+#undef DMA_V
+#undef KIND
+#undef KLOAD8
+#undef NEARFIX
+#undef RESCALE
+#undef ROT
+#undef PKW
+#undef PAF
+#undef VFR
+#undef WFR
+#undef PIN
+#undef MF
+#undef EX
+#undef GAPA
+#undef GAPB
+#undef VRD
+#undef WRD
+#undef KRD
+#undef STEP
+#undef ENDW
+}
+#undef WAIT_BAR
 #undef SBAR
 }
 
@@ -467,6 +683,7 @@
 constexpr size_t WS_CTL = 0, CTL_ZERO_BYTES = 64 * 1024;
 constexpr size_t WS_G = 1 * MiB;
 constexpr size_t WS_U2048 = 1 * MiB + 768 * 1024;
+constexpr size_t WS_KN2B = 26 * MiB + 512 * 1024;
 constexpr size_t WS_WQKV = 2 * MiB;
 constexpr size_t WS_WF = 5 * MiB;
 constexpr size_t WS_WO = 7 * MiB;
@@ -624,7 +841,7 @@
     const float* rel_bias = args.in[10]; const float* w_out = args.in[11]; const float* norm_ffn_g = args.in[12]; const float* w_up = args.in[13];
     const float* conv_w = args.in[14]; const float* conv_b = args.in[15]; const float* w_down = args.in[16]; const float* norm_final_g = args.in[17];
     float* out = args.out;
-    float* Gt = (float*)(ws + WS_G); float* U2048 = (float*)(ws + WS_U2048);
+    float* Gt = (float*)(ws + WS_G); float* U2048 = (float*)(ws + WS_U2048); float* knorm2 = (float*)(ws + WS_KN2B);
     bf16* Wqkv_t = (bf16*)(ws + WS_WQKV); bf16* Wf_t = (bf16*)(ws + WS_WF); bf16* Wo_t = (bf16*)(ws + WS_WO); bf16* Wup_t = (bf16*)(ws + WS_WUP); bf16* Wd_t = (bf16*)(ws + WS_WD);
     bf16* XN = (bf16*)(ws + WS_XN); bf16* Qb = (bf16*)(ws + WS_Q); bf16* Kb = (bf16*)(ws + WS_K); bf16* Vb = (bf16*)(ws + WS_V);
     bf16* HE = (bf16*)(ws + WS_HE); bf16* EO = (bf16*)(ws + WS_EO); bf16* DM = (bf16*)(ws + WS_DM); bf16* YC = (bf16*)(ws + WS_YC); bf16* ACT = (bf16*)(ws + WS_ACT);
@@ -659,6 +876,7 @@
               Gt[idx] = s * 0.08838834764831845f;
           }
           __syncthreads(); }
+        for (int idx = gt; idx < M * 8; idx += NGT) knorm2[idx] = 0.f;
         { LAS float* scr = (LAS float*)(F.lds + RING_OFF + F.wave * 16384);
           constexpr int I_QKV = 16 * 48, I_O = 3 * 8 * 32, I_UP = 16 * 176, I_D = 44 * 32, NITEMS = I_QKV + I_O + I_UP + I_D;
           for (int it = gw; it < NITEMS; it += NGW) {
@@ -732,7 +950,7 @@
     if (IN(2)) {
         { pg8::Gemm g{XN + D, Wqkv_t, D, (size_t)256 * D * 2, (size_t)128 * D * 2, (size_t)256 * D * 2, (size_t)128 * D * 2, 0, 0};
           pg8::StaticOrder S; S.init(M / 256, 1536 / 256, F.G, (int)blockIdx.x);
-          pg8::EpiQKV E{Qb, (size_t)(WS_K - WS_Q) / 2, 0.125f * LOG2E};
+          pg8::EpiQKV E{Qb, (size_t)(WS_K - WS_Q) / 2, 0.125f * LOG2E, knorm2};
           pg8::gemm_phase<pg8::EpiQKV, pg8::StaticOrder>(F.lds + RING_OFF, g, S, E); }
         {
           pg8::Gemm g{Wf_t, HE, D, (size_t)256 * D * 2, (size_t)128 * D * 2, (size_t)256 * D * 2, (size_t)128 * D * 2, 1, (size_t)8192 * D * 2};
@@ -765,10 +983,11 @@
           pg8::EpiDFT E{YC, fourier_b, U2048};
           pg8::gemm_phase<pg8::EpiDFT, pg8::OneUnit>(F.lds + RING_OFF, g, S, E); }
         float lam;
-        { const float a = lq1[F.lane] * lk1[F.lane], c = lq2[F.lane] * lk2[F.lane]; lam = expf(wave_sum(a)) - expf(wave_sum(c)) + 0.2f; }
+        { const float a = lq1[F.lane] * lk1[F.lane], c = lq2[F.lane] * lk2[F.lane]; lam = expf(wave_sum(a)) - expf(wave_sum(c)) + 0.2f; lam = __uint_as_float(__builtin_amdgcn_readfirstlane(__float_as_uint(lam))); }
         REP(3) for (int uix = F.vcu; uix < 512; uix += F.G) {
             const int grp = uix / 32, qblk = uix % 32; const int b = grp >> 2, h = grp & 3;
-            att::attn_unit(b, h, qblk, (const att::bf16*)Qb, (const att::bf16*)Kb, (const att::bf16*)Vb, YC, rel_bias, subln_g, lam, (char*)lds);
+            if (!att::attn_unit_v3(b, h, qblk, (const att::bf16*)Qb, (const att::bf16*)Kb, (const att::bf16*)Vb, YC, rel_bias, subln_g, knorm2, lam, F.lds))
+                att::attn_unit(b, h, qblk, (const att::bf16*)Qb, (const att::bf16*)Kb, (const att::bf16*)Vb, YC, rel_bias, subln_g, lam, (char*)lds);
         }
         if (IN(3) && IN(5)) GRID_BAR();
     }
```

New measurement: 827.4 us. -8.7%, faster.
